# Optimization experiments

Hardware: AMD Instinct MI355X
Metric: run time of the kernel (lower is better)

The kernel has to match this reference:

```python
"""One inference step of a 1-layer hybrid decoder trunk.

Layer: adaLN(c) -> pre-RMSNorm -> ONE combined input projection whose columns feed two parallel token mixers:
  A) native sparse attention (NSA): shared QK-normed rotary queries, three branches with their own K/V
     (compressed blocks, top-k selected blocks gathered, sliding window), combined by per-head sigmoid gates;
  B) chunked causal spatial-gating MLP (gMLP): u * (tril(W_s) v_norm + b) per channel group within 128-chunks.
Each mixer output is multiplied by its own SiLU gate path, projected to D_MODEL, merged with per-channel
sigmoid gates (one per branch), passed through one output projection and added with the adaLN gate.

Inputs: x_prompt (BATCH, SEQ, D_MODEL); x_sample (DEC_BATCH, DEC_SEQ, D_MODEL);
  cache_k_cmp, cache_v_cmp, cache_k_slc, cache_v_slc: (DEPTH, N_POOL, PAGE_SIZE, N_KV, HEAD_DIM) paged K/V rows;
  cache_k_win, cache_v_win: (DEPTH, DEC_BATCH, min(WINDOW, PAST_LEN), N_KV, HEAD_DIM) window buffers;
  page_table (DEC_BATCH, N_PAGES) int32; c_prompt (BATCH, D_MODEL); c_sample (DEC_BATCH, D_MODEL); weights.
Returns (y_prompt (BATCH, SEQ, D_MODEL), y_sample (DEC_BATCH, DEC_SEQ, D_MODEL),
  p_k_cmp, p_v_cmp, p_k_slc, p_v_slc: (DEPTH, BATCH, SEQ, N_KV, HEAD_DIM) new prompt K/V rows,
  p_k_win, p_v_win: (DEPTH, BATCH, min(WINDOW, SEQ), N_KV, HEAD_DIM) prompt window buffers,
  s_k_cmp, s_v_cmp, s_k_slc, s_v_slc: (DEPTH, DEC_BATCH, DEC_SEQ, N_KV, HEAD_DIM) new sample K/V rows,
  s_k_win, s_v_win: (DEPTH, DEC_BATCH, min(WINDOW, PAST_LEN), N_KV, HEAD_DIM) updated window buffers,
  s_v_chunk: (DEPTH, DEC_BATCH, DEC_SEQ, WIDTH_B) normalised v rows opening the new 128-chunk).
"""
import jax, jax.numpy as jnp
from jax import lax
import numpy as np

D_MODEL = 1024
BATCH = 8
SEQ = 2048
DEPTH = 1
DEC_BATCH = 128
DEC_SEQ = 1
PAST_LEN = 2048
PAGE_SIZE = 128

HEAD_DIM = 64
N_HEADS = 8
N_KV = 2
GQA = N_HEADS // N_KV
WIDTH_A = N_HEADS * HEAD_DIM
KV_WIDTH = N_KV * HEAD_DIM
L_CMP = 32
L_SLC = 64
N_SEL = 8
WINDOW = 512
Q_BLOCK = 128
FORCE_BONUS = 1.0e4
ROPE_THETA = 10000.0
CHUNK = 128
N_GROUPS_B = 4
WIDTH_B = 512
GROUP_W_B = WIDTH_B // N_GROUPS_B
D_IN = WIDTH_A + 6 * KV_WIDTH + 3 * N_HEADS + WIDTH_A + 3 * WIDTH_B + 2 * D_MODEL
EPS = 1e-6
NEG = -1e30


def rms_norm(x, g):
    xf = x.astype(jnp.float32)
    y = xf * lax.rsqrt(jnp.mean(xf * xf, axis=-1, keepdims=True) + EPS)
    return (y * g.astype(jnp.float32)).astype(x.dtype)


def layer_norm(x, g, b):
    xf = x.astype(jnp.float32)
    mu = jnp.mean(xf, axis=-1, keepdims=True)
    var = jnp.mean(jnp.square(xf - mu), axis=-1, keepdims=True)
    y = (xf - mu) * lax.rsqrt(var + EPS) * g.astype(jnp.float32) + b.astype(jnp.float32)
    return y.astype(x.dtype)


def rope(x, pos):
    half = HEAD_DIM // 2
    inv = ROPE_THETA ** (-jnp.arange(half, dtype=jnp.float32) * 2.0 / HEAD_DIM)
    ang = pos.astype(jnp.float32)[:, None] * inv[None, :]
    shape = (pos.shape[0],) + (1,) * (x.ndim - 3) + (half,)
    cos, sin = jnp.cos(ang).reshape(shape), jnp.sin(ang).reshape(shape)
    xf = x.astype(jnp.float32)
    x1, x2 = xf[..., :half], xf[..., half:]
    return jnp.concatenate([x1 * cos - x2 * sin, x2 * cos + x1 * sin], axis=-1).astype(x.dtype)


def compress(rows, pos_emb, w):
    B, T = rows.shape[:2]
    blocks = rows.reshape(B, T // L_CMP, L_CMP, N_KV, HEAD_DIM)
    pooled = jnp.mean(blocks + pos_emb[:, None, :], axis=2)
    return pooled @ w


def nsa_core(q, qpos, kc, vc, ks, vs, kw, vw, kwpos):
    B, Tq = q.shape[:2]
    dt = q.dtype
    scale = HEAD_DIM ** -0.5
    qg = q.reshape(B, Tq, N_KV, GQA, HEAD_DIM)
    NC = kc.shape[1]
    cend = (jnp.arange(NC, dtype=jnp.int32) + 1) * L_CMP - 1
    mc = (cend[None, :] <= qpos[:, None])[None, :, None, None, :]
    s_c = jnp.einsum('bqgrd,bcgd->bqgrc', qg, kc).astype(jnp.float32) * scale
    p_c = jax.nn.softmax(jnp.where(mc, s_c, NEG), axis=-1) * mc
    o_c = jnp.einsum('bqgrc,bcgd->bqgrd', p_c.astype(dt), vc)
    NS = ks.shape[1] // L_SLC
    ratio = L_SLC // L_CMP
    imp = p_c.sum(axis=3).reshape(B, Tq, N_KV, NS, ratio).sum(axis=-1)
    blk = jnp.arange(NS, dtype=jnp.int32)
    qblk = qpos // L_SLC
    forced = ((blk[None, :] == 0) | (blk[None, :] == qblk[:, None])).astype(jnp.float32)
    causal_blk = blk[None, :] <= qblk[:, None]
    imp = jnp.where(causal_blk[None, :, None, :], imp + FORCE_BONUS * forced[None, :, None, :], NEG)
    n_sel = min(N_SEL, NS)
    _, idx = lax.top_k(imp, n_sel)
    ksb = ks.reshape(B, NS, L_SLC, N_KV, HEAD_DIM).transpose(0, 3, 1, 2, 4)
    vsb = vs.reshape(B, NS, L_SLC, N_KV, HEAD_DIM).transpose(0, 3, 1, 2, 4)
    idx_t = idx.transpose(0, 2, 1, 3)
    gather = jax.vmap(jax.vmap(lambda blocks, ids: blocks[ids]))
    k_sel = gather(ksb, idx_t)
    v_sel = gather(vsb, idx_t)
    s_s = jnp.einsum('bqgrd,bgqnld->bqgrnl', qg, k_sel).astype(jnp.float32) * scale
    kpos_s = idx_t[..., None] * L_SLC + jnp.arange(L_SLC, dtype=jnp.int32)
    m_s = (kpos_s <= qpos[None, None, :, None, None]).transpose(0, 2, 1, 3, 4)[:, :, :, None]
    s_s = jnp.where(m_s, s_s, NEG).reshape(B, Tq, N_KV, GQA, n_sel * L_SLC)
    p_s = jax.nn.softmax(s_s, axis=-1).reshape(B, Tq, N_KV, GQA, n_sel, L_SLC)
    o_s = jnp.einsum('bqgrnl,bgqnld->bqgrd', p_s.astype(dt), v_sel)
    m_w = ((kwpos[None, :] <= qpos[:, None]) & (kwpos[None, :] > qpos[:, None] - WINDOW)
           & (kwpos[None, :] >= 0))[None, :, None, None, :]
    s_w = jnp.einsum('bqgrd,bkgd->bqgrk', qg, kw).astype(jnp.float32) * scale
    p_w = jax.nn.softmax(jnp.where(m_w, s_w, NEG), axis=-1)
    o_w = jnp.einsum('bqgrk,bkgd->bqgrd', p_w.astype(dt), vw)
    shp = (B, Tq, N_HEADS, HEAD_DIM)
    return (o_c.reshape(shp), o_s.reshape(shp), o_w.reshape(shp))


def spatial_mix(vn, w_s, b_s):
    B, T, _ = vn.shape
    Lc = min(CHUNK, T)
    vc = vn.reshape(B, T // Lc, Lc, N_GROUPS_B, GROUP_W_B)
    ws = jnp.tril(w_s[:, :Lc, :Lc])
    s = jnp.einsum('gij,bcjgd->bcigd', ws, vc) + b_s[:, :Lc].T[None, None, :, :, None]
    return s.reshape(B, T, WIDTH_B)


def mixer_inputs(x, c, pos, w_ada, b_ada, norm_g, w_in, q_norm_g, k_norm_g, vnorm_g, vnorm_b):
    B, T, _ = x.shape
    mod = c @ w_ada + b_ada
    shift, scale, gate = jnp.split(mod, 3, axis=-1)
    h = rms_norm(x, norm_g) * (1.0 + scale[:, None]) + shift[:, None]
    proj = h @ w_in
    sizes = (WIDTH_A, 6 * KV_WIDTH, 3 * N_HEADS, WIDTH_A, WIDTH_B, WIDTH_B, WIDTH_B, D_MODEL, D_MODEL)
    cuts = [int(v) for v in np.cumsum(sizes)[:-1]]
    q, kv, nsa_g, z_a, u, v, z_b, g_a, g_b = jnp.split(proj, cuts, axis=-1)
    q = rope(rms_norm(q.reshape(B, T, N_HEADS, HEAD_DIM), q_norm_g), pos)
    kv = kv.reshape(B, T, 2, 3, N_KV, HEAD_DIM)
    keys = rope(rms_norm(kv[:, :, 0], k_norm_g), pos)
    vals = kv[:, :, 1]
    vn = layer_norm(v, vnorm_g, vnorm_b)
    return gate, q, keys, vals, nsa_g, z_a, u, vn, z_b, g_a, g_b


def mixer_output(x, gate, o_c, o_s, o_w, nsa_g, z_a, u, s_b, z_b, g_a, g_b, w_br_a, w_br_b, w_out):
    B, T, _ = x.shape
    gw = jax.nn.sigmoid(nsa_g).reshape(B, T, N_HEADS, 3, 1)
    o_a = gw[:, :, :, 0] * o_c + gw[:, :, :, 1] * o_s + gw[:, :, :, 2] * o_w
    a = (o_a.reshape(B, T, WIDTH_A) * jax.nn.silu(z_a)) @ w_br_a
    b = (u * s_b * jax.nn.silu(z_b)) @ w_br_b
    m = jax.nn.sigmoid(g_a) * a + jax.nn.sigmoid(g_b) * b
    return x + gate[:, None] * (m @ w_out)


def prompt_layer(x, c, lw):
    (w_ada, b_ada, norm_g, w_in, q_norm_g, k_norm_g, pe_k, pe_v, w_ck, w_cv,
     vnorm_g, vnorm_b, w_s, b_s, w_br_a, w_br_b, w_out) = lw
    B, S, _ = x.shape
    pos = jnp.arange(S, dtype=jnp.int32)
    gate, q, keys, vals, nsa_g, z_a, u, vn, z_b, g_a, g_b = mixer_inputs(
        x, c, pos, w_ada, b_ada, norm_g, w_in, q_norm_g, k_norm_g, vnorm_g, vnorm_b)
    k_cmp, k_slc, k_win = keys[:, :, 0], keys[:, :, 1], keys[:, :, 2]
    v_cmp, v_slc, v_win = vals[:, :, 0], vals[:, :, 1], vals[:, :, 2]
    kc = compress(k_cmp, pe_k, w_ck)
    vc = compress(v_cmp, pe_v, w_cv)
    pad = ((0, 0), (WINDOW, 0), (0, 0), (0, 0))
    kw_pad, vw_pad = jnp.pad(k_win, pad), jnp.pad(v_win, pad)
    band = WINDOW + Q_BLOCK

    def block(i):
        start = i * Q_BLOCK
        qb = lax.dynamic_slice_in_dim(q, start, Q_BLOCK, axis=1)
        qpos = start + jnp.arange(Q_BLOCK, dtype=jnp.int32)
        kwb = lax.dynamic_slice_in_dim(kw_pad, start, band, axis=1)
        vwb = lax.dynamic_slice_in_dim(vw_pad, start, band, axis=1)
        kwpos = start - WINDOW + jnp.arange(band, dtype=jnp.int32)
        return nsa_core(qb, qpos, kc, vc, k_slc, v_slc, kwb, vwb, kwpos)

    outs = lax.map(block, jnp.arange(S // Q_BLOCK, dtype=jnp.int32))
    o_c, o_s, o_w = [o.transpose(1, 0, 2, 3, 4).reshape(B, S, N_HEADS, HEAD_DIM) for o in outs]
    s_b = spatial_mix(vn, w_s, b_s)
    y = mixer_output(x, gate, o_c, o_s, o_w, nsa_g, z_a, u, s_b, z_b, g_a, g_b, w_br_a, w_br_b, w_out)
    wb = min(WINDOW, S)
    return y, (k_cmp, v_cmp, k_slc, v_slc, k_win[:, S - wb:], v_win[:, S - wb:])


def sample_layer(x, c, caches, page_table, lw):
    (w_ada, b_ada, norm_g, w_in, q_norm_g, k_norm_g, pe_k, pe_v, w_ck, w_cv,
     vnorm_g, vnorm_b, w_s, b_s, w_br_a, w_br_b, w_out) = lw
    cache_k_cmp, cache_v_cmp, cache_k_slc, cache_v_slc, cache_k_win, cache_v_win = caches
    B, T_new, _ = x.shape
    past = page_table.shape[1] * PAGE_SIZE
    pos = past + jnp.arange(T_new, dtype=jnp.int32)
    gate, q, keys, vals, nsa_g, z_a, u, vn, z_b, g_a, g_b = mixer_inputs(
        x, c, pos, w_ada, b_ada, norm_g, w_in, q_norm_g, k_norm_g, vnorm_g, vnorm_b)
    k_cmp, k_slc, k_win = keys[:, :, 0], keys[:, :, 1], keys[:, :, 2]
    v_cmp, v_slc, v_win = vals[:, :, 0], vals[:, :, 1], vals[:, :, 2]
    total = past + T_new
    t_pad = -(-total // L_SLC) * L_SLC

    def full_rows(pool, new):
        rows = pool[page_table].reshape(B, past, N_KV, HEAD_DIM).astype(new.dtype)
        tail = jnp.zeros((B, t_pad - total, N_KV, HEAD_DIM), new.dtype)
        return jnp.concatenate([rows, new, tail], axis=1)

    kc = compress(full_rows(cache_k_cmp, k_cmp), pe_k, w_ck)
    vc = compress(full_rows(cache_v_cmp, v_cmp), pe_v, w_cv)
    ks_full = full_rows(cache_k_slc, k_slc)
    vs_full = full_rows(cache_v_slc, v_slc)
    wb = cache_k_win.shape[1]
    kw = jnp.concatenate([cache_k_win.astype(k_win.dtype), k_win], axis=1)
    vw = jnp.concatenate([cache_v_win.astype(v_win.dtype), v_win], axis=1)
    kwpos = past - wb + jnp.arange(wb + T_new, dtype=jnp.int32)
    o_c, o_s, o_w = nsa_core(q, pos, kc, vc, ks_full, vs_full, kw, vw, kwpos)
    s_b = spatial_mix(vn, w_s, b_s)
    y = mixer_output(x, gate, o_c, o_s, o_w, nsa_g, z_a, u, s_b, z_b, g_a, g_b, w_br_a, w_br_b, w_out)
    return y, (k_cmp, v_cmp, k_slc, v_slc, kw[:, T_new:], vw[:, T_new:], vn)


def setup_inputs(seed: int = 0) -> dict:
    key = jax.random.key(seed)
    ks = jax.random.split(key, 28)
    n_pages = PAST_LEN // PAGE_SIZE
    n_pool = (DEC_BATCH * n_pages * 5) // 4
    wb = min(WINDOW, PAST_LEN)

    def nrm(k, shape, s=1.0):
        return jax.random.normal(k, shape, jnp.float32) * s

    page_table = jax.random.permutation(ks[0], n_pool)[: DEC_BATCH * n_pages]
    page_table = page_table.reshape(DEC_BATCH, n_pages).astype(jnp.int32)
    paged = (DEPTH, n_pool, PAGE_SIZE, N_KV, HEAD_DIM)
    win = (DEPTH, DEC_BATCH, wb, N_KV, HEAD_DIM)
    return {
        'x_prompt': nrm(ks[1], (BATCH, SEQ, D_MODEL)),
        'x_sample': nrm(ks[2], (DEC_BATCH, DEC_SEQ, D_MODEL)),
        'cache_k_cmp': nrm(ks[3], paged),
        'cache_v_cmp': nrm(ks[4], paged),
        'cache_k_slc': nrm(ks[5], paged),
        'cache_v_slc': nrm(ks[6], paged),
        'cache_k_win': nrm(ks[7], win),
        'cache_v_win': nrm(ks[8], win),
        'page_table': page_table,
        'c_prompt': nrm(ks[9], (BATCH, D_MODEL)),
        'c_sample': nrm(ks[10], (DEC_BATCH, D_MODEL)),
        'w_ada': nrm(ks[11], (DEPTH, D_MODEL, 3 * D_MODEL), 0.5 * D_MODEL ** -0.5),
        'b_ada': nrm(ks[12], (DEPTH, 3 * D_MODEL), 0.02),
        'norm_g': 1.0 + nrm(ks[13], (DEPTH, D_MODEL), 0.02),
        'w_in': nrm(ks[14], (DEPTH, D_MODEL, D_IN), D_MODEL ** -0.5),
        'q_norm_g': 1.0 + nrm(ks[15], (DEPTH, HEAD_DIM), 0.02),
        'k_norm_g': 1.0 + nrm(ks[16], (DEPTH, HEAD_DIM), 0.02),
        'cmp_pos_k': nrm(ks[17], (DEPTH, L_CMP, HEAD_DIM), 0.1),
        'cmp_pos_v': nrm(ks[18], (DEPTH, L_CMP, HEAD_DIM), 0.1),
        'w_cmp_k': nrm(ks[19], (DEPTH, HEAD_DIM, HEAD_DIM), HEAD_DIM ** -0.5),
        'w_cmp_v': nrm(ks[20], (DEPTH, HEAD_DIM, HEAD_DIM), HEAD_DIM ** -0.5),
        'vnorm_g': 1.0 + nrm(ks[21], (DEPTH, WIDTH_B), 0.02),
        'vnorm_b': nrm(ks[22], (DEPTH, WIDTH_B), 0.02),
        'w_s': nrm(ks[23], (DEPTH, N_GROUPS_B, CHUNK, CHUNK), CHUNK ** -0.5),
        'b_s': 1.0 + nrm(ks[24], (DEPTH, N_GROUPS_B, CHUNK), 0.02),
        'w_br_a': nrm(ks[25], (DEPTH, WIDTH_A, D_MODEL), WIDTH_A ** -0.5),
        'w_br_b': nrm(ks[26], (DEPTH, WIDTH_B, D_MODEL), WIDTH_B ** -0.5),
        'w_out': nrm(ks[27], (DEPTH, D_MODEL, D_MODEL), D_MODEL ** -0.5),
    }


def reference(x_prompt, x_sample, cache_k_cmp, cache_v_cmp, cache_k_slc, cache_v_slc,
              cache_k_win, cache_v_win, page_table, c_prompt, c_sample,
              w_ada, b_ada, norm_g, w_in, q_norm_g, k_norm_g, cmp_pos_k, cmp_pos_v,
              w_cmp_k, w_cmp_v, vnorm_g, vnorm_b, w_s, b_s, w_br_a, w_br_b, w_out):
    xp, xs = x_prompt, x_sample
    p_states, s_states = [], []
    for l in range(DEPTH):
        lw = (w_ada[l], b_ada[l], norm_g[l], w_in[l], q_norm_g[l], k_norm_g[l], cmp_pos_k[l],
              cmp_pos_v[l], w_cmp_k[l], w_cmp_v[l], vnorm_g[l], vnorm_b[l], w_s[l], b_s[l],
              w_br_a[l], w_br_b[l], w_out[l])
        xp, st_p = prompt_layer(xp, c_prompt, lw)
        caches = (cache_k_cmp[l], cache_v_cmp[l], cache_k_slc[l], cache_v_slc[l],
                  cache_k_win[l], cache_v_win[l])
        xs, st_s = sample_layer(xs, c_sample, caches, page_table, lw)
        p_states.append(st_p)
        s_states.append(st_s)
    p_k_cmp, p_v_cmp, p_k_slc, p_v_slc, p_k_win, p_v_win = [jnp.stack(z) for z in zip(*p_states)]
    s_k_cmp, s_v_cmp, s_k_slc, s_v_slc, s_k_win, s_v_win, s_v_chunk = [jnp.stack(z) for z in zip(*s_states)]
    return (xp, xs, p_k_cmp, p_v_cmp, p_k_slc, p_v_slc, p_k_win, p_v_win,
            s_k_cmp, s_v_cmp, s_k_slc, s_v_slc, s_k_win, s_v_win, s_v_chunk)
```

## Files before the change

### kernel.hip

```cpp
#include <hip/hip_runtime.h>
#include <hip/hip_cooperative_groups.h>
#include <cstdio>
#include <cstdint>
namespace cg = cooperative_groups;

#ifndef MK_N_LAUNCHES
#define MK_N_LAUNCHES 1
#endif
#define MK_REP0 1
#define MK_REP1 1
#define MK_REP2 1
#define MK_REP3 1
#define MK_REP4 1
#define MK_REP5 1
#define MK_REP6 1

#define LAS __attribute__((address_space(3)))
typedef unsigned short bf16_t;
typedef short bf16x8 __attribute__((ext_vector_type(8)));
typedef short bf16x4 __attribute__((ext_vector_type(4)));
typedef float f32x4 __attribute__((ext_vector_type(4)));
typedef float f32x2 __attribute__((ext_vector_type(2)));
typedef unsigned u32x4 __attribute__((ext_vector_type(4)));
typedef unsigned u32x2 __attribute__((ext_vector_type(2)));

constexpr int DM = 1024, SEQ = 2048, NBATCH = 8, MP = NBATCH * SEQ, NSB = 128, MTOT = MP + NSB, MPAD = 16640;
constexpr int NIN = 5632;
constexpr int LQ = 0, LK = 512, LV = 896, LZA = 1280, LU = 1792, LVB = 2304, LZB = 2816, LGA = 3328, LGB = 4352, LNSA = 5376;
constexpr float C2Q = 0.125f * 1.4426950408889634f;
constexpr float NEGBIG = -1e30f, MINIT = -1e29f;
constexpr size_t O_YP = 0, O_YS = 16777216, O_PKC = 16908288, O_PVC = 19005440, O_PKS = 21102592, O_PVS = 23199744, O_PKW = 25296896, O_PVW = 25821184,
                 O_SKC = 26345472, O_SVC = 26361856, O_SKS = 26378240, O_SVS = 26394624, O_SKW = 26411008, O_SVW = 34799616, O_SVCH = 43188224, O_END = 43253760;
constexpr size_t MiB = 1u << 20;
constexpr size_t WS_ROPE = 0, WS_MOD = 1 * MiB, WS_WTIN = 3 * MiB, WS_WTBR = 14 * MiB, WS_WTOUT = 16 * MiB, WS_TRIL = 18 * MiB, WS_KC = 18 * MiB + 512 * 1024, WS_VCT = WS_KC + 128 * 1024,
                 WS_KCS = 19 * MiB, WS_VCS = 23 * MiB, WS_VT = 27 * MiB, WS_H = 40 * MiB, WS_AB = 73 * MiB, WS_ACT = 106 * MiB, WS_GBUF = 285 * MiB, WS_END = 355 * MiB;
constexpr size_t WS_CTL = 768 * 1024, CTL_BYTES = 16384;
constexpr int LDS_BYTES = 151552, LDS_XB = LDS_BYTES - 64;
constexpr int LDS_EPI = 131072, EPI_PITCH = 144, EPI_WAVE = 16 * EPI_PITCH;
static_assert(LDS_EPI + 8 * EPI_WAVE <= LDS_XB - 64, "epilogue staging");

struct Params { const float* in[28]; float* out; unsigned char* ws; int ph_lo, ph_hi; };

__device__ __forceinline__ unsigned f2bf(float f) { unsigned u = __builtin_bit_cast(unsigned, f); return (u + 0x7fffu + ((u >> 16) & 1u)) >> 16; }
__device__ __forceinline__ unsigned cvt_pk_bf16(float lo, float hi);
__device__ __forceinline__ unsigned pk2(float lo, float hi) { return cvt_pk_bf16(lo, hi); }
__device__ __forceinline__ float bf2f(unsigned b) { return __builtin_bit_cast(float, (b & 0xffffu) << 16); }
typedef __bf16 bf16x2_t __attribute__((ext_vector_type(2)));
__device__ __forceinline__ unsigned cvt_pk_bf16(float lo, float hi) { const f32x2 v = {lo, hi}; const bf16x2_t b = __builtin_convertvector(v, bf16x2_t); return __builtin_bit_cast(unsigned, b); }
__device__ __forceinline__ void stage_store_rows(LAS unsigned char* sw, int lane, int fr, int fq, const u32x2 (&w)[2][2], bf16_t* dst0, size_t pitch, int nrows) {
#pragma unroll
    for (int bj = 0; bj < 2; ++bj)
#pragma unroll
        for (int n = 0; n < 2; ++n) *(LAS u32x2*)(sw + fr * EPI_PITCH + (32 * bj + 16 * n + 4 * fq) * 2) = w[bj][n];
    const int r = lane >> 3, ch = lane & 7;
    const u32x4 v0 = *(const LAS u32x4*)(sw + r * EPI_PITCH + ch * 16), v1 = *(const LAS u32x4*)(sw + (r + 8) * EPI_PITCH + ch * 16);
    if (r < nrows) *(u32x4*)(dst0 + (size_t)r * pitch + ch * 8) = v0;
    if (r + 8 < nrows) *(u32x4*)(dst0 + (size_t)(r + 8) * pitch + ch * 8) = v1;
}
__device__ __forceinline__ float sigmoidf_(float x) { return __builtin_amdgcn_rcpf(1.0f + __builtin_amdgcn_exp2f(x * -1.4426950408889634f)); }
__device__ __forceinline__ float wave_sum(float v) {
#pragma unroll
    for (int o = 1; o < 64; o <<= 1) v += __shfl_xor(v, o);
    return v;
}
__device__ __forceinline__ float wave_max(float v) {
#pragma unroll
    for (int o = 1; o < 64; o <<= 1) v = fmaxf(v, __shfl_xor(v, o));
    return v;
}
__device__ __forceinline__ float row0_bcast(float m) {
    const unsigned u = __builtin_bit_cast(unsigned, m);
    const unsigned a = __builtin_amdgcn_permlane16_swap(u, u, false, false)[0];
    return __builtin_bit_cast(float, __builtin_amdgcn_permlane32_swap(a, a, false, false)[0]);
}
__device__ __forceinline__ void unpack4(u32x2 w, float (&f)[4]) { f[0] = bf2f(w.x); f[1] = bf2f(w.x >> 16); f[2] = bf2f(w.y); f[3] = bf2f(w.y >> 16); }

namespace pg8 {
constexpr int BM = 256, BK = 64, HALF = 128, HTB = HALF * BK * 2, STAGE_BYTES = 8 * HTB, NXCD = 8, WGM = 8;
__host__ __device__ __forceinline__ int lds_byte(int r, int c) { const int st = (r >> 4) * 2 + (c >> 5), rr = r & 15, cc = c & 31, ob = rr * 64 + cc * 2; return st * 1024 + (ob ^ (((ob >> 9) & 1) << 5)); }
__host__ __device__ __forceinline__ void stage_rc(int b, int& R, int& C) { const int st = b / 1024, sb = b % 1024, swz = sb ^ (((sb >> 9) & 1) << 5); R = (st >> 1) * 16 + swz / 64; C = (st & 1) * 32 + (swz % 64) / 2; }

struct Unit { int pm, pn, kofs, keep; };
struct Gemm { const bf16_t* A; const bf16_t* Bt; int lda, ldb, K; };

struct StaticOrder {
    int nM, nN, nwg, G, c;
    __device__ void init(int nM_, int nN_, int G_, int c_) { nM = nM_; nN = nN_; nwg = nM * nN; G = G_; c = c_; }
    __device__ bool tile(int i, int& pm, int& pn) const {
        const long L = (long)i * G + c; if (L >= nwg) return false;
        int wgid = (int)L; { const int q = nwg / NXCD, r = nwg % NXCD, xcd = wgid % NXCD, off = wgid / NXCD; wgid = (xcd < r ? xcd * (q + 1) : r * (q + 1) + (xcd - r) * q) + off; }
        const int nig = WGM * nN, gid = wgid / nig, fm = gid * WGM, gsz = (nM - fm) < WGM ? (nM - fm) : WGM;
        pm = fm + ((wgid % nig) % gsz); pn = (wgid % nig) / gsz; return true;
    }
    __device__ bool next(int i, Unit& u) const { u.kofs = 0; u.keep = 0; return tile(i, u.pm, u.pn); }
};
struct PairOrder {
    StaticOrder S;
    __device__ bool next(int i, Unit& u) const { u.kofs = (i & 1) * 512; u.keep = (i & 1) ? 0 : 1; return S.tile(i >> 1, u.pm, u.pn); }
};

template <class Epi, class Sched>
__device__ __forceinline__ void gemm_phase(LAS unsigned char* lds, const Gemm g, const Sched& S, const Epi& E) {
    const int tid = threadIdx.x, wid = __builtin_amdgcn_readfirstlane(tid >> 6), lane = tid & 63, wr = wid >> 2, wc = wid & 3, fr = lane & 15, fq = lane >> 4;
    const int nt = g.K / BK;
    unsigned voffA[2], voffB[2];
#pragma unroll
    for (int i = 0; i < 2; ++i) { int R, C; stage_rc(tid * 16 + i * 8192, R, C); voffA[i] = (unsigned)(R * g.lda + C) * 2u; voffB[i] = (unsigned)(R * g.ldb + C) * 2u; }
    const size_t kstep = (size_t)(BK * 2);
    const size_t hstepA = (size_t)HALF * g.lda * 2, hstepB = (size_t)HALF * g.ldb * 2, tstepA = 2 * hstepA, tstepB = 2 * hstepB;
    const unsigned ldsw = (unsigned)wid * 1024u;
    const int aoff = lds_byte(wr * 64 + fr, fq * 8), boff = lds_byte(wc * 32 + fr, fq * 8);
#define PG8_SA(b, h) (((b) * 2 + (h)) * HTB)
#define PG8_SB(b, h) ((4 + (b) * 2 + (h)) * HTB)
#define PG8_STAGE(bufoff, gbase, voff) do { _Pragma("unroll") for (int _i = 0; _i < 2; ++_i) \
        __builtin_amdgcn_global_load_lds((const unsigned*)((const char*)(gbase) + (voff)[_i]), (LAS unsigned*)(lds + (bufoff) + ldsw + _i * 8192), 16, 0, 0); } while (0)
#define PG8_LDA(dst, b, h) do { _Pragma("unroll") for (int m = 0; m < 4; ++m) _Pragma("unroll") for (int k = 0; k < 2; ++k) dst[m][k] = *(const LAS bf16x8*)(lds + PG8_SA(b, h) + aoff + m * 2048 + k * 1024); } while (0)
#define PG8_LDB(dst, b, h) do { _Pragma("unroll") for (int n = 0; n < 2; ++n) _Pragma("unroll") for (int k = 0; k < 2; ++k) dst[n][k] = *(const LAS bf16x8*)(lds + PG8_SB(b, h) + boff + n * 2048 + k * 1024); } while (0)
#define PG8_MMA(ai, bj, At, Bt) do { __builtin_amdgcn_s_setprio(1); _Pragma("unroll") for (int m = 0; m < 4; ++m) _Pragma("unroll") for (int n = 0; n < 2; ++n) _Pragma("unroll") for (int k = 0; k < 2; ++k) \
        acc[ai][bj][m][n] = __builtin_amdgcn_mfma_f32_16x16x32_bf16(Bt[n][k], At[m][k], acc[ai][bj][m][n], 0, 0, 0); __builtin_amdgcn_s_setprio(0); } while (0)
#define PG8_WAIT_V(n) asm volatile("s_waitcnt vmcnt(" #n ")" ::: "memory")
#define PG8_WAIT_L(n) asm volatile("s_waitcnt lgkmcnt(" #n ")" ::: "memory")
#define PG8_BAR __builtin_amdgcn_s_barrier()
#define PG8_SCHED __builtin_amdgcn_sched_barrier(0)
    Unit cur, nxt; int ui = 0;
    if (!S.next(0, cur)) return;
    f32x4 acc[2][2][4][2];
#pragma unroll
    for (int a = 0; a < 2; ++a)
#pragma unroll
        for (int b = 0; b < 2; ++b)
#pragma unroll
            for (int m = 0; m < 4; ++m)
#pragma unroll
                for (int n = 0; n < 2; ++n) acc[a][b][m][n] = (f32x4){0.f, 0.f, 0.f, 0.f};
    bf16x8 At[4][2], B0[2][2], B1[2][2];
    const char* cA = (const char*)g.A + (size_t)cur.pm * tstepA + (size_t)cur.kofs * 2; const char* cB = (const char*)g.Bt + (size_t)cur.pn * tstepB + (size_t)cur.kofs * 2;
    PG8_STAGE(PG8_SB(0, 0), cB, voffB); PG8_STAGE(PG8_SB(0, 1), cB + hstepB, voffB); PG8_STAGE(PG8_SA(0, 0), cA, voffA); PG8_STAGE(PG8_SA(0, 1), cA + hstepA, voffA);
    if (wr == 1) PG8_BAR;
    PG8_WAIT_V(2); PG8_BAR;
    PG8_STAGE(PG8_SB(1, 0), cB + kstep, voffB); PG8_STAGE(PG8_SA(1, 0), cA + kstep, voffA); PG8_STAGE(PG8_SB(1, 1), cB + hstepB + kstep, voffB);
    PG8_WAIT_V(6); PG8_BAR;
    for (;;) {
        const bool has_next = S.next(ui + 1, nxt);
        const char* nA = has_next ? (const char*)g.A + (size_t)nxt.pm * tstepA + (size_t)nxt.kofs * 2 : cA; const char* nB = has_next ? (const char*)g.Bt + (size_t)nxt.pn * tstepB + (size_t)nxt.kofs * 2 : cB;
        for (int t = 0; t < nt; t += 2) {
            const bool last = (t == nt - 2);
            const char* a1 = cA + (size_t)(t + 1) * kstep;
            const char* a2 = last ? nA : cA + (size_t)(t + 2) * kstep; const char* b2 = last ? nB : cB + (size_t)(t + 2) * kstep;
            const char* a3 = a2 + kstep; const char* b3 = b2 + kstep;
            PG8_LDB(B0, 0, 0); PG8_LDB(B1, 0, 1); PG8_SCHED; PG8_LDA(At, 0, 0); PG8_STAGE(PG8_SA(1, 1), a1 + hstepA, voffA);
            PG8_WAIT_V(8); PG8_WAIT_L(0); PG8_BAR; PG8_MMA(0, 0, At, B0); PG8_MMA(0, 1, At, B1); PG8_BAR; PG8_SCHED;
            PG8_LDA(At, 0, 1); PG8_STAGE(PG8_SB(0, 0), b2, voffB); PG8_STAGE(PG8_SB(0, 1), b2 + hstepB, voffB); PG8_STAGE(PG8_SA(0, 0), a2, voffA);
            PG8_WAIT_V(8); PG8_WAIT_L(0); PG8_BAR; PG8_MMA(1, 0, At, B0); PG8_MMA(1, 1, At, B1); PG8_BAR; PG8_SCHED;
            PG8_LDB(B0, 1, 0); PG8_LDB(B1, 1, 1); PG8_SCHED; PG8_LDA(At, 1, 0); PG8_STAGE(PG8_SA(0, 1), a2 + hstepA, voffA);
            PG8_WAIT_V(8); PG8_WAIT_L(0); PG8_BAR; PG8_MMA(0, 0, At, B0); PG8_MMA(0, 1, At, B1); PG8_BAR; PG8_SCHED;
            PG8_LDA(At, 1, 1); PG8_STAGE(PG8_SB(1, 0), b3, voffB); PG8_STAGE(PG8_SB(1, 1), b3 + hstepB, voffB); PG8_STAGE(PG8_SA(1, 0), a3, voffA);
            PG8_WAIT_V(8); PG8_WAIT_L(0); PG8_BAR; PG8_MMA(1, 0, At, B0); PG8_MMA(1, 1, At, B1); PG8_BAR; PG8_SCHED;
        }
        if (wr == 0) PG8_BAR;
        E(acc, cur, wr, wc, fr, fq);
        if (!has_next) break;
        if (!cur.keep) {
#pragma unroll
            for (int a = 0; a < 2; ++a)
#pragma unroll
                for (int b = 0; b < 2; ++b)
#pragma unroll
                    for (int m = 0; m < 4; ++m)
#pragma unroll
                        for (int n = 0; n < 2; ++n) acc[a][b][m][n] = (f32x4){0.f, 0.f, 0.f, 0.f};
        }
        cur = nxt; cA = nA; cB = nB; ++ui;
        if (wr == 1) PG8_BAR;
    }
    PG8_WAIT_V(0);
    PG8_BAR;
#undef PG8_SA
#undef PG8_SB
#undef PG8_STAGE
#undef PG8_LDA
#undef PG8_LDB
#undef PG8_MMA
#undef PG8_WAIT_V
#undef PG8_WAIT_L
#undef PG8_BAR
#undef PG8_SCHED
}
}

struct EpiInProj {
    bf16_t* ACT; bf16_t* VT; bf16_t* GB; float* out; const float* qng; const float* kng; const float* rope; LAS unsigned char* stg;
    __device__ __forceinline__ void operator()(f32x4 (&acc)[2][2][4][2], const pg8::Unit& u, int wr, int wc, int fr, int fq) const {
        const int pn = u.pn;
        int type = 0, slot = 0;
        if (pn < 2) { type = 1; slot = 4 * pn + wc; }
        else if (pn == 2 || (pn == 3 && wc < 2)) { type = 2; slot = 4 * (pn - 2) + wc; }
        else if (pn == 3 || pn == 4) { type = 3; slot = 4 * (pn - 3) + wc - 2; }
        const int rbase = u.pm * 256 + wr * 64 + fr;
        if (type == 1 || type == 2) {
            const float* gn = (type == 1) ? qng : kng;
            f32x4 g4[2][2];
#pragma unroll
            for (int bj = 0; bj < 2; ++bj)
#pragma unroll
                for (int n = 0; n < 2; ++n) g4[bj][n] = *(const f32x4*)(gn + 32 * bj + 16 * n + 4 * fq);
            const int br = slot >> 1, kvh = slot & 1;
#pragma unroll
            for (int ai = 0; ai < 2; ++ai)
#pragma unroll
                for (int m = 0; m < 4; ++m) {
                    const int row = rbase + ai * 128 + m * 16;
                    float ss = 0.f;
#pragma unroll
                    for (int bj = 0; bj < 2; ++bj)
#pragma unroll
                        for (int n = 0; n < 2; ++n) { const f32x4 v = acc[ai][bj][m][n]; ss += (v[0] * v[0] + v[1] * v[1]) + (v[2] * v[2] + v[3] * v[3]); }
                    ss += __shfl_xor(ss, 16); ss += __shfl_xor(ss, 32);
                    const float rinv = __builtin_amdgcn_rsqf(ss * (1.0f / 64.0f) + 1e-6f);
                    const int pos = (row < MP) ? (row & (SEQ - 1)) : SEQ;
                    const bool live = row < MTOT;
                    long obase = -1;
                    if (type == 2 && live) {
                        if (row < MP) {
                            const int t = row & (SEQ - 1), b = row >> 11;
                            if (br == 0) obase = (long)O_PKC + (long)row * 128 + kvh * 64;
                            else if (br == 1) obase = (long)O_PKS + (long)row * 128 + kvh * 64;
                            else if (t >= 1536) obase = (long)O_PKW + ((long)(b * 512 + t - 1536) * 2 + kvh) * 64;
                        } else {
                            const int sb = row - MP;
                            if (br == 0) obase = (long)O_SKC + sb * 128 + kvh * 64;
                            else if (br == 1) obase = (long)O_SKS + sb * 128 + kvh * 64;
                            else obase = (long)O_SKW + ((long)(sb * 512 + 511) * 2 + kvh) * 64;
                        }
                    }
                    u32x2 wst[2][2];
#pragma unroll
                    for (int n = 0; n < 2; ++n) {
                        const f32x4 cs0 = *(const f32x4*)(rope + ((size_t)pos * 32 + 16 * n + 4 * fq) * 2);
                        const f32x4 cs1 = *(const f32x4*)(rope + ((size_t)pos * 32 + 16 * n + 4 * fq) * 2 + 4);
                        const float cc[4] = {cs0[0], cs0[2], cs1[0], cs1[2]}, sn[4] = {cs0[1], cs0[3], cs1[1], cs1[3]};
                        f32x4 o0, o1;
#pragma unroll
                        for (int j = 0; j < 4; ++j) {
                            const float y0 = acc[ai][0][m][n][j] * rinv * g4[0][n][j], y1 = acc[ai][1][m][n][j] * rinv * g4[1][n][j];
                            o0[j] = y0 * cc[j] - y1 * sn[j]; o1[j] = y1 * cc[j] + y0 * sn[j];
                        }
                        const float qs = (type == 1) ? C2Q : 1.0f;
                        wst[0][n].x = cvt_pk_bf16(o0[0] * qs, o0[1] * qs); wst[0][n].y = cvt_pk_bf16(o0[2] * qs, o0[3] * qs); wst[1][n].x = cvt_pk_bf16(o1[0] * qs, o1[1] * qs); wst[1][n].y = cvt_pk_bf16(o1[2] * qs, o1[3] * qs);
                        if (type == 2 && obase >= 0) { const int dcol = 16 * n + 4 * fq; *(f32x4*)(out + obase + dcol) = o0; *(f32x4*)(out + obase + 32 + dcol) = o1; }
                    }
                    { const int row0 = row - fr; stage_store_rows(stg + (wr * 4 + wc) * EPI_WAVE, fq * 16 + fr, fr, fq, wst, ACT + (size_t)row0 * NIN + ((type == 1) ? LQ : LK) + 64 * slot, NIN, MTOT - row0); }
                }
        } else if (type == 3) {
            const int br = slot >> 1, kvh = slot & 1;
#pragma unroll
            for (int ai = 0; ai < 2; ++ai)
#pragma unroll
                for (int m = 0; m < 4; ++m) {
                    const int row = rbase + ai * 128 + m * 16;
                    if (row < MTOT) {
                        long obase = -1;
                        if (row < MP) {
                            const int t = row & (SEQ - 1), b = row >> 11;
                            if (br == 0) obase = (long)O_PVC + (long)row * 128 + kvh * 64;
                            else if (br == 1) obase = (long)O_PVS + (long)row * 128 + kvh * 64;
                            else if (t >= 1536) obase = (long)O_PVW + ((long)(b * 512 + t - 1536) * 2 + kvh) * 64;
                            bf16_t* vt = VT + ((size_t)(b * 6 + slot) * 64) * SEQ + t;
#pragma unroll
                            for (int bj = 0; bj < 2; ++bj)
#pragma unroll
                                for (int n = 0; n < 2; ++n)
#pragma unroll
                                    for (int j = 0; j < 4; ++j) vt[(size_t)(32 * bj + 16 * n + 4 * fq + j) * SEQ] = (bf16_t)f2bf(acc[ai][bj][m][n][j]);
                        } else {
                            const int sb = row - MP;
                            if (br == 0) obase = (long)O_SVC + sb * 128 + kvh * 64;
                            else if (br == 1) obase = (long)O_SVS + sb * 128 + kvh * 64;
                            else obase = (long)O_SVW + ((long)(sb * 512 + 511) * 2 + kvh) * 64;
                        }
                        if (obase >= 0) {
#pragma unroll
                            for (int bj = 0; bj < 2; ++bj)
#pragma unroll
                                for (int n = 0; n < 2; ++n) *(f32x4*)(out + obase + 32 * bj + 16 * n + 4 * fq) = acc[ai][bj][m][n];
                        }
                    }
                }
        } else if (pn >= 13 && pn <= 20) {
            bf16_t* gp = GB + ((size_t)((u.pm * 8 + (pn - 13)) * 8 + wr * 4 + wc) * 32) * 256 + (size_t)(fq * 16 + fr) * 4;
#pragma unroll
            for (int ai = 0; ai < 2; ++ai)
#pragma unroll
                for (int m = 0; m < 4; ++m)
#pragma unroll
                    for (int bj = 0; bj < 2; ++bj)
#pragma unroll
                        for (int n = 0; n < 2; ++n) {
                            const f32x4 v = acc[ai][bj][m][n];
                            u32x2 w; w.x = cvt_pk_bf16(sigmoidf_(v[0]), sigmoidf_(v[1])); w.y = cvt_pk_bf16(sigmoidf_(v[2]), sigmoidf_(v[3]));
                            *(u32x2*)(gp + (size_t)(((ai * 4 + m) * 2 + bj) * 2 + n) * 256) = w;
                        }
        } else {
            const int mode = (pn <= 6) ? 1 : (pn <= 10) ? 0 : (pn <= 12) ? 1 : 2;
            LAS unsigned char* sw = stg + (wr * 4 + wc) * EPI_WAVE; const int lane = fq * 16 + fr;
#pragma unroll
            for (int ai = 0; ai < 2; ++ai)
#pragma unroll
                for (int m = 0; m < 4; ++m) {
                    const int row0 = u.pm * 256 + wr * 64 + ai * 128 + m * 16;
                    u32x2 w[2][2];
#pragma unroll
                    for (int bj = 0; bj < 2; ++bj)
#pragma unroll
                        for (int n = 0; n < 2; ++n) {
                            f32x4 v = acc[ai][bj][m][n];
#pragma unroll
                            for (int j = 0; j < 4; ++j) { const float sg = sigmoidf_(v[j]); v[j] = (mode == 0) ? v[j] : (mode == 1) ? v[j] * sg : sg; }
                            w[bj][n].x = cvt_pk_bf16(v[0], v[1]); w[bj][n].y = cvt_pk_bf16(v[2], v[3]);
                        }
                    stage_store_rows(sw, lane, fr, fq, w, ACT + (size_t)row0 * NIN + 256 * pn + 64 * wc, NIN, MTOT - row0);
                }
        }
    }
};

struct EpiMix {
    const bf16_t* GB; bf16_t* M;
    __device__ __forceinline__ void operator()(f32x4 (&acc)[2][2][4][2], const pg8::Unit& u, int wr, int wc, int fr, int fq) const {
        const int rbase = u.pm * 256 + wr * 64 + fr, cbase = u.pn * 256 + 64 * wc + 4 * fq;
        const bf16_t* ga = GB + ((size_t)((u.pm * 8 + u.pn) * 8 + wr * 4 + wc) * 32) * 256 + (size_t)(fq * 16 + fr) * 4;
        const bf16_t* gb = ga + (size_t)4 * 8 * 32 * 256;
#pragma unroll
        for (int ai = 0; ai < 2; ++ai) {
            u32x2 gsb[16], gsa[16];
#pragma unroll
            for (int f = 0; f < 16; ++f) { gsb[f] = *(const u32x2*)(gb + (ai * 16 + f) * 256); if (u.keep) gsa[f] = *(const u32x2*)(ga + (ai * 16 + f) * 256); }
#pragma unroll
            for (int m = 0; m < 4; ++m) {
                const int row = rbase + ai * 128 + m * 16;
#pragma unroll
                for (int bj = 0; bj < 2; ++bj)
#pragma unroll
                    for (int n = 0; n < 2; ++n) {
                        const int f = (m * 2 + bj) * 2 + n;
                        float sb[4]; unpack4(gsb[f], sb);
                        if (u.keep) {
                            float sa[4]; unpack4(gsa[f], sa);
#pragma unroll
                            for (int j = 0; j < 4; ++j) acc[ai][bj][m][n][j] *= sa[j] * __builtin_amdgcn_rcpf(sb[j]);
                        } else if (row < MP) {
                            const f32x4 v = acc[ai][bj][m][n];
                            u32x2 w; w.x = cvt_pk_bf16(v[0] * sb[0], v[1] * sb[1]); w.y = cvt_pk_bf16(v[2] * sb[2], v[3] * sb[3]);
                            *(u32x2*)(M + (size_t)row * DM + cbase + 32 * bj + 16 * n) = w;
                        }
                    }
            }
        }
    }
};

struct EpiOut {
    const float* xp; const float* xs; const float* MOD; float* out;
    __device__ __forceinline__ void operator()(f32x4 (&acc)[2][2][4][2], const pg8::Unit& u, int wr, int wc, int fr, int fq) const {
        const int rbase = u.pm * 256 + wr * 64 + fr, cbase = u.pn * 256 + wc * 32 + 4 * fq;
        const float* gr = MOD + (size_t)(rbase >> 11) * 3072 + 2048;
        f32x4 gv[2][2];
#pragma unroll
        for (int bj = 0; bj < 2; ++bj)
#pragma unroll
            for (int n = 0; n < 2; ++n) gv[bj][n] = *(const f32x4*)(gr + cbase + 128 * bj + 16 * n);
#pragma unroll
        for (int ai = 0; ai < 2; ++ai) {
            f32x4 xv[4][2][2];
#pragma unroll
            for (int m = 0; m < 4; ++m)
#pragma unroll
                for (int bj = 0; bj < 2; ++bj)
#pragma unroll
                    for (int n = 0; n < 2; ++n) xv[m][bj][n] = __builtin_nontemporal_load((const f32x4*)(xp + (size_t)(rbase + ai * 128 + m * 16) * DM + cbase + 128 * bj + 16 * n));
#pragma unroll
            for (int m = 0; m < 4; ++m)
#pragma unroll
                for (int bj = 0; bj < 2; ++bj)
#pragma unroll
                    for (int n = 0; n < 2; ++n)
                        __builtin_nontemporal_store(xv[m][bj][n] + gv[bj][n] * acc[ai][bj][m][n], (f32x4*)(out + O_YP + (size_t)(rbase + ai * 128 + m * 16) * DM + cbase + 128 * bj + 16 * n));
        }
    }
};

__device__ __forceinline__ void transpose_item(const float* src, int src_ld, int nvalid, bf16_t* dst, int dst_ld, LAS float* scr, int lane) {
    float tv[64];
    const int cc = lane & 31, ccl = cc < nvalid ? cc : 0;
#pragma unroll
    for (int i = 0; i < 64; ++i) tv[i] = src[(size_t)(2 * i + (lane >> 5)) * src_ld + ccl];
#pragma unroll
    for (int hf = 0; hf < 2; ++hf) {
#pragma unroll
        for (int i = 0; i < 32; ++i) scr[(2 * i + (lane >> 5)) * 33 + cc] = (cc < nvalid) ? tv[32 * hf + i] : 0.f;
        asm volatile("s_waitcnt lgkmcnt(0)" ::: "memory");
        const int c = lane & 7;
#pragma unroll
        for (int j = 0; j < 4; ++j) { const int n = (lane >> 3) + 8 * j; const LAS float* sp = scr + (8 * c) * 33 + n;
            u32x4 o; o.x = pk2(sp[0 * 33], sp[1 * 33]); o.y = pk2(sp[2 * 33], sp[3 * 33]); o.z = pk2(sp[4 * 33], sp[5 * 33]); o.w = pk2(sp[6 * 33], sp[7 * 33]);
            *(u32x4*)(dst + (size_t)n * dst_ld + 64 * hf + 8 * c) = o; }
        asm volatile("s_waitcnt lgkmcnt(0)" ::: "memory");
    }
}

__device__ __forceinline__ void pool_item(const Params& P, LAS float* scr, int it, int lane_in) {
    int lane = lane_in; asm volatile("" : "+v"(lane));
    unsigned char* ws = P.ws;
    const int sb = it >> 5, pg = (it >> 1) & 15, which = it & 1;
    const int page = ((const int*)P.in[8])[sb * 16 + pg];
    const float* src = P.in[2 + which] + (size_t)page * 128 * 128;
    const float* pe = P.in[17 + which]; const float* w = P.in[19 + which];
    const int d0 = (2 * lane) & 63;
    float p0 = 0.f, p1 = 0.f;
#pragma unroll 8
    for (int r = 0; r < 32; ++r) { const f32x2 v = *(const f32x2*)(pe + r * 64 + d0); p0 += v[0]; p1 += v[1]; }
#pragma unroll
    for (int cb = 0; cb < 4; ++cb) {
        f32x2 v[32];
#pragma unroll
        for (int r = 0; r < 32; ++r) v[r] = __builtin_nontemporal_load((const f32x2*)(src + (size_t)(cb * 32 + r) * 128 + 2 * lane));
        float s0 = 0.f, s1 = 0.f;
#pragma unroll
        for (int r = 0; r < 32; ++r) { s0 += v[r][0]; s1 += v[r][1]; }
        scr[d0 * 8 + cb * 2 + (lane >> 5)] = (s0 + p0) * (1.0f / 32.0f); scr[(d0 + 1) * 8 + cb * 2 + (lane >> 5)] = (s1 + p1) * (1.0f / 32.0f);
    }
    asm volatile("s_waitcnt lgkmcnt(0)" ::: "memory");
    float a[8];
#pragma unroll
    for (int q = 0; q < 8; ++q) a[q] = 0.f;
#pragma unroll 8
    for (int d = 0; d < 64; ++d) { const float wv = w[d * 64 + lane]; const f32x4 pa = *(const LAS f32x4*)(scr + d * 8), pb = *(const LAS f32x4*)(scr + d * 8 + 4);
        a[0] += pa[0] * wv; a[1] += pa[1] * wv; a[2] += pa[2] * wv; a[3] += pa[3] * wv; a[4] += pb[0] * wv; a[5] += pb[1] * wv; a[6] += pb[2] * wv; a[7] += pb[3] * wv; }
    float* dst = (float*)(ws + (which ? WS_VCS : WS_KCS));
#pragma unroll
    for (int q = 0; q < 8; ++q) dst[((size_t)(sb * 2 + (q & 1)) * 64 + 4 * pg + (q >> 1)) * 64 + lane] = a[q];
    asm volatile("s_waitcnt lgkmcnt(0)" ::: "memory");

}

__device__ __forceinline__ void p0_prologue(const Params& P, LAS unsigned char* lds, int gw, int NGW, int lane_p, int wave, int gtid, int NT) {
    unsigned char* ws = P.ws;
    LAS float* scr = (LAS float*)(lds + wave * 16384);
    constexpr int I_MOD = 9 * 48, I_WIN = 8 * 176, I_WBR = 8 * 32, I_WOUT = 8 * 32, I_POOL = NSB * 16 * 2;
    constexpr int POOL_P0 = 1616 + 776;
    constexpr int I_TOTAL = I_MOD + I_WIN + I_WBR + I_WOUT + I_POOL;
    constexpr int I_TR = I_WIN + I_WBR + I_WOUT;
    const bool modw = gw < I_MOD; const int io = gw - I_MOD;
    static_assert(I_TR == 1920 && I_POOL == 4096 && I_MOD == 432 && POOL_P0 == 1616 + 776, "the deal below is written for these counts and a 2048-wave grid");
    for (int stp = 0;; ++stp) {
        int it;
        if (NGW != 2048) { it = gw + stp * NGW; if (it >= I_MOD + I_TR + POOL_P0) break; }
        else if (modw) { if (stp == 0) it = gw; else break; }
        else {
            const int j = io - 776;
            const int nT = (io < 776) ? 1 : (j < 304 ? 2 : 1), nP = (io < 776) ? 2 : 1;
            if (stp >= nT + nP) break;
            if (stp < nT) it = I_MOD + ((io < 776) ? io : (stp == 0 ? 776 + j : 1616 + j));
            else it = I_MOD + I_TR + (stp - nT == 0 ? io : 1616 + io);
        }
        int lane = lane_p; asm volatile("" : "+v"(lane));
        if (it < I_MOD) {
            const int mt = it / 48, ng = it % 48, lr = lane & 15, kq = lane >> 4;
            int arow_i = 16 * mt + lr; if (arow_i > 135) arow_i = 135;
            const float* arow = ((arow_i < 8) ? P.in[9] + (size_t)arow_i * DM : P.in[10] + (size_t)(arow_i - 8) * DM) + 4 * kq;
            const float* bp = P.in[11] + (size_t)(4 * kq) * 3072 + 64 * ng + 4 * lr;
            f32x4 macc[4];
#pragma unroll
            for (int nt = 0; nt < 4; ++nt) macc[nt] = (f32x4){0.f, 0.f, 0.f, 0.f};
            f32x4 a0[4], b0[16], a1[4], b1[16];
#define MOD_LOAD(A_, B_, k0) do { _Pragma("unroll") for (int j = 0; j < 4; ++j) { A_[j] = *(const f32x4*)(arow + (k0) + 16 * j); \
                _Pragma("unroll") for (int e = 0; e < 4; ++e) B_[4 * j + e] = *(const f32x4*)(bp + (size_t)((k0) + 16 * j + e) * 3072); } } while (0)
#define MOD_MMA(A_, B_) do { _Pragma("unroll") for (int j = 0; j < 4; ++j) _Pragma("unroll") for (int e = 0; e < 4; ++e) _Pragma("unroll") for (int nt = 0; nt < 4; ++nt) \
                macc[nt] = __builtin_amdgcn_mfma_f32_16x16x4f32(A_[j][e], B_[4 * j + e][nt], macc[nt], 0, 0, 0); } while (0)
            MOD_LOAD(a0, b0, 0);
            for (int k0 = 0; k0 < DM; k0 += 128) {
                MOD_LOAD(a1, b1, k0 + 64);
                __builtin_amdgcn_sched_barrier(0);
                MOD_MMA(a0, b0);
                __builtin_amdgcn_sched_barrier(0);
                if (k0 + 128 < DM) MOD_LOAD(a0, b0, k0 + 128);
                __builtin_amdgcn_sched_barrier(0);
                MOD_MMA(a1, b1);
                __builtin_amdgcn_sched_barrier(0);
            }
#undef MOD_LOAD
#undef MOD_MMA
            float* MOD = (float*)(ws + WS_MOD);
            const f32x4 bb = *(const f32x4*)(P.in[12] + 64 * ng + 4 * lr);
#pragma unroll
            for (int r = 0; r < 4; ++r) { const int row = 16 * mt + 4 * kq + r;
                if (row < 136) *(f32x4*)(MOD + (size_t)row * 3072 + 64 * ng + 4 * lr) = (f32x4){macc[0][r] + bb[0], macc[1][r] + bb[1], macc[2][r] + bb[2], macc[3][r] + bb[3]}; }
            continue;
        }
        it -= I_MOD;
        if (it < I_WIN) {
            const int kb = it / 176, nb = it % 176;
            const int pn = nb >> 3, bj = (nb >> 2) & 1, wc = nb & 3;
            const int L0 = 256 * pn + 64 * wc + 32 * bj;
            int srcc, nvalid;
            if (L0 < 1280) { srcc = L0; nvalid = 32; } else if (L0 < LNSA) { srcc = L0 + 24; nvalid = 32; } else if (L0 == LNSA) { srcc = 1280; nvalid = 24; } else { srcc = 0; nvalid = 0; }
            transpose_item(P.in[14] + (size_t)(128 * kb) * 5400 + srcc, 5400, nvalid, (bf16_t*)(ws + WS_WTIN) + (size_t)(32 * nb) * DM + 128 * kb, DM, scr, lane);
            continue;
        }
        it -= I_WIN;
        if (it < I_WBR) {
            const int kb = it / 32, nb = it % 32;
            const float* src = (kb < 4) ? P.in[25] + (size_t)(128 * kb) * DM : P.in[26] + (size_t)(128 * (kb - 4)) * DM;
            const int L0 = 256 * (nb >> 3) + 64 * (nb & 3) + 32 * ((nb >> 2) & 1);
            transpose_item(src + L0, DM, 32, (bf16_t*)(ws + WS_WTBR) + (size_t)(32 * nb) * DM + 128 * kb, DM, scr, lane);
            continue;
        }
        it -= I_WBR;
        if (it < I_WOUT) {
            const int kb = it / 32, nb = it % 32;
            transpose_item(P.in[27] + (size_t)(128 * kb) * DM + 32 * nb, DM, 32, (bf16_t*)(ws + WS_WTOUT) + (size_t)(32 * nb) * DM + 128 * kb, DM, scr, lane);
            continue;
        }
        it -= I_WOUT;
        pool_item(P, scr, it, lane);
    }
    float* rope = (float*)(ws + WS_ROPE);
    for (int i = gtid; i < 2049 * 32; i += NT) {
        const int pos = i >> 5, k = i & 31;
        double invd = 1.0;
        for (int q = 0; q < k; ++q) invd *= 0.7498942093324559;
        const float ang = (float)pos * (float)invd;
        const double rev = (double)ang * 0.15915494309189535;
        const float fr = (float)(rev - __builtin_rint(rev));
        rope[2 * i] = __builtin_amdgcn_cosf(fr); rope[2 * i + 1] = __builtin_amdgcn_sinf(fr);
    }
    bf16_t* tril = (bf16_t*)(ws + WS_TRIL);
    for (int i = gtid; i < 4 * 128 * 128; i += NT) { const int r = (i >> 7) & 127, cidx = i & 127; tril[i] = (cidx <= r) ? (bf16_t)f2bf(P.in[23][i]) : (bf16_t)0; }
    for (int tk = blockIdx.x; tk < 2 * NSB * 2; tk += gridDim.x) {
        const int w2 = tk >> 8, sb = (tk >> 1) & 127, half = tk & 1;
        const f32x4* src = (const f32x4*)P.in[6 + w2] + (size_t)sb * 512 * 32 + 32 + half * 8176; f32x4* dst = (f32x4*)(P.out + (w2 ? O_SVW : O_SKW)) + (size_t)sb * 512 * 32 + half * 8176;
        f32x4 cv[16];
#pragma unroll
        for (int u = 0; u < 16; ++u) { const int i = threadIdx.x + 512 * u; if (i < 8176) cv[u] = __builtin_nontemporal_load(src + i); }
#pragma unroll
        for (int u = 0; u < 16; ++u) { const int i = threadIdx.x + 512 * u; if (i < 8176) __builtin_nontemporal_store(cv[u], dst + i); }
    }
}

__device__ __forceinline__ void p1_hrows(const Params& P, int gw, int NGW, int lane) {
    const float* MOD = (const float*)(P.ws + WS_MOD); bf16_t* H = (bf16_t*)(P.ws + WS_H); const float* ng = P.in[13];
    for (int row0 = gw; row0 < MPAD; row0 += 4 * NGW) {
        f32x4 v[4][4];
#pragma unroll
        for (int q = 0; q < 4; ++q) { const int row = row0 + q * NGW; const int rr = row < MTOT ? row : 0;
            const float* xr = (rr < MP) ? P.in[0] + (size_t)rr * DM : P.in[1] + (size_t)(rr - MP) * DM;
#pragma unroll
            for (int j = 0; j < 4; ++j) v[q][j] = __builtin_nontemporal_load((const f32x4*)xr + lane + 64 * j); }
#pragma unroll
        for (int q = 0; q < 4; ++q) {
            const int row = row0 + q * NGW;
            if (row >= MPAD) break;
            unsigned long long* o8 = (unsigned long long*)(H + (size_t)row * DM) + lane;
            if (row >= MTOT) {
#pragma unroll
                for (int j = 0; j < 4; ++j) o8[64 * j] = 0ull;
                continue; }
            const float* md = (row < MP) ? MOD + (size_t)(row >> 11) * 3072 : MOD + (size_t)(8 + row - MP) * 3072;
            float s = 0.f;
#pragma unroll
            for (int j = 0; j < 4; ++j) s += (v[q][j][0] * v[q][j][0] + v[q][j][1] * v[q][j][1]) + (v[q][j][2] * v[q][j][2] + v[q][j][3] * v[q][j][3]);
            const float rstd = rsqrtf(wave_sum(s) * (1.0f / DM) + 1e-6f);
#pragma unroll
            for (int j = 0; j < 4; ++j) {
                const int col = 4 * lane + 256 * j;
                const f32x4 g = *(const f32x4*)(ng + col), sh = *(const f32x4*)(md + col), sc = *(const f32x4*)(md + 1024 + col);
                const f32x4 h = (v[q][j] * rstd) * g * (sc + 1.0f) + sh;
                o8[64 * j] = (unsigned long long)pk2(h[0], h[1]) | ((unsigned long long)pk2(h[2], h[3]) << 32);
            }
        }
    }
}

__device__ __forceinline__ void p3_compress(const Params& P, LAS unsigned char* lds, int gw, int NGW, int lane, int wave) {
    LAS float* scr = (LAS float*)(lds + wave * 1024);
    for (int it = gw; it < NBATCH * 64 * 2 * 2; it += NGW) {
        const int b = it >> 8, c = (it >> 2) & 63, kvh = (it >> 1) & 1, which = it & 1;
        const float* src = P.out + (which ? O_PVC : O_PKC) + ((size_t)(b * SEQ + 32 * c) * 2 + kvh) * 64;
        const float* pe = P.in[17 + which]; const float* w = P.in[19 + which];
        float s = 0.f;
#pragma unroll
        for (int r = 0; r < 32; ++r) s += src[(size_t)r * 128 + lane] + pe[r * 64 + lane];
        scr[lane] = s * (1.0f / 32.0f);
        asm volatile("s_waitcnt lgkmcnt(0)" ::: "memory");
        float a = 0.f;
#pragma unroll 8
        for (int d = 0; d < 64; ++d) a += scr[d] * w[d * 64 + lane];
        if (which == 0) ((bf16_t*)(P.ws + WS_KC))[((size_t)(b * 64 + c) * 2 + kvh) * 64 + lane] = (bf16_t)f2bf(a);
        else ((bf16_t*)(P.ws + WS_VCT))[((size_t)(b * 2 + kvh) * 64 + lane) * 64 + c] = (bf16_t)f2bf(a);
        asm volatile("s_waitcnt lgkmcnt(0)" ::: "memory");
    }
}

constexpr int A_TILE = 32768, A_IMP = 3 * A_TILE, A_IMPS = A_IMP + 8 * 32 * 33 * 4, A_SEL = A_IMPS + 2 * 32 * 33 * 4;
static_assert(A_SEL + 256 <= LDS_XB, "attention LDS map");
#define ATT_BAR() do { asm volatile("s_waitcnt lgkmcnt(0)" ::: "memory"); __builtin_amdgcn_s_barrier(); asm volatile("" ::: "memory"); } while (0)

struct TileSrc { const bf16_t* kb; const bf16_t* v0; const bf16_t* v1; unsigned kpitch, vpitch; };
__device__ __forceinline__ TileSrc attn_tile_src(const Params& P, int b, int T, int n_slc, int lo) {
    TileSrc s;
    if (T == 0) { s.kb = (const bf16_t*)(P.ws + WS_KC) + (size_t)b * 64 * 128; s.v0 = (const bf16_t*)(P.ws + WS_VCT) + (size_t)(b * 2) * 4096; s.v1 = s.v0 + 4096; s.kpitch = 128; s.vpitch = 64; }
    else {
        const bool slc = T <= n_slc; const int j = slc ? T - 1 : lo + (T - 1 - n_slc), br = slc ? 1 : 2;
        s.kb = (const bf16_t*)(P.ws + WS_ACT) + ((size_t)b * SEQ + 64 * j) * NIN + LK + 128 * br;
        s.v0 = (const bf16_t*)(P.ws + WS_VT) + ((size_t)(b * 6 + 2 * br) * 64) * SEQ + 64 * j; s.v1 = s.v0 + (size_t)64 * SEQ; s.kpitch = NIN; s.vpitch = SEQ;
    }
    return s;
}
__device__ __forceinline__ void attn_dma(LAS unsigned char* buf, const TileSrc& s, int wave, int lane_in) {
    int lane = lane_in; asm volatile("" : "+v"(lane));
    const int r = 8 * wave + (lane >> 3), ch = (lane & 7) ^ (lane >> 3);
#pragma unroll
    for (int i = 0; i < 2; ++i) {
        __builtin_amdgcn_global_load_lds((const unsigned*)(s.kb + (size_t)r * s.kpitch + i * 64 + ch * 8), (LAS unsigned*)(buf + (wave + 8 * i) * 1024), 16, 0, 0);
        __builtin_amdgcn_global_load_lds((const unsigned*)((i ? s.v1 : s.v0) + (size_t)r * s.vpitch + ch * 8), (LAS unsigned*)(buf + 16384 + (wave + 8 * i) * 1024), 16, 0, 0);
    }
}

constexpr float ATT_M0 = -30.f, ATT_THR = 12.f;
template <int MODE>
__device__ __forceinline__ void attn_tile(const LAS unsigned char* Kg, const LAS unsigned char* Vg, const bf16x8 (&qf)[2][2], f32x4 (&O)[4][2], float (&mrun)[2], float (&lrun)[2], f32x4 (&s)[2][4],
                                          int lane_in, int kbase, const int (&qpos)[2], const float (&cinit)[2], bool emask) {
    int lane = lane_in; asm volatile("" : "+v"(lane));
    const int lr = lane & 15, grp = lane >> 4, sw = lr & 7;
    const float c0[2] = {cinit[0] - mrun[0], cinit[1] - mrun[1]};
#pragma unroll
    for (int kt = 0; kt < 4; ++kt) {
        const bf16x8 k0 = *(const LAS bf16x8*)(Kg + (16 * kt + lr) * 128 + ((grp ^ sw) << 4));
        const bf16x8 k1 = *(const LAS bf16x8*)(Kg + (16 * kt + lr) * 128 + (((4 + grp) ^ sw) << 4));
#pragma unroll
        for (int qt = 0; qt < 2; ++qt) {
            const f32x4 a = __builtin_amdgcn_mfma_f32_16x16x32_bf16(k0, qf[qt][0], (f32x4){c0[qt], c0[qt], c0[qt], c0[qt]}, 0, 0, 0);
            s[qt][kt] = __builtin_amdgcn_mfma_f32_16x16x32_bf16(k1, qf[qt][1], a, 0, 0, 0);
        }
    }
    bf16x8 vf[2][4];
#pragma unroll
    for (int c2 = 0; c2 < 2; ++c2)
#pragma unroll
        for (int dt = 0; dt < 4; ++dt) {
            const LAS unsigned char* vr = Vg + (16 * dt + lr) * 128 + 8 * (grp & 1);
            const u32x2 lo = *(const LAS u32x2*)(vr + (((4 * c2 + (grp >> 1)) ^ sw) << 4));
            const u32x2 hi = *(const LAS u32x2*)(vr + (((4 * c2 + 2 + (grp >> 1)) ^ sw) << 4));
            const u32x4 vv = {lo.x, lo.y, hi.x, hi.y};
            vf[c2][dt] = __builtin_bit_cast(bf16x8, vv);
        }
    if (emask) {
#pragma unroll
        for (int qt = 0; qt < 2; ++qt)
#pragma unroll
            for (int kt = 0; kt < 4; ++kt)
#pragma unroll
                for (int r = 0; r < 4; ++r) {
                    const int key = 16 * kt + 4 * grp + r;
                    bool valid;
                    if (MODE == 0) valid = key < ((qpos[qt] + 1) >> 5);
                    else if (MODE == 1) valid = (kbase + key <= qpos[qt]);
                    else { const int kp = kbase + key; valid = (kp <= qpos[qt]) && (kp > qpos[qt] - 512); }
                    s[qt][kt][r] = valid ? s[qt][kt][r] : NEGBIG;
                }
    }
    float mx[2];
#pragma unroll
    for (int qt = 0; qt < 2; ++qt) {
#define FMX(a, b) __builtin_amdgcn_fmed3f((a), (b), __builtin_inff())
        float m0 = FMX(FMX(s[qt][0][0], s[qt][0][1]), FMX(s[qt][0][2], s[qt][0][3]));
#pragma unroll
        for (int kt = 1; kt < 4; ++kt) m0 = FMX(m0, FMX(FMX(s[qt][kt][0], s[qt][kt][1]), FMX(s[qt][kt][2], s[qt][kt][3])));
        mx[qt] = row0_bcast(m0);
#undef FMX
    }
    if (__any((int)(fmaxf(mx[0], mx[1]) > ATT_THR))) {
#pragma unroll
        for (int qt = 0; qt < 2; ++qt) {
            const float delta = fmaxf(mx[qt], 0.f), f = __builtin_amdgcn_exp2f(-delta);
            mrun[qt] += delta; lrun[qt] *= f;
#pragma unroll
            for (int dt = 0; dt < 4; ++dt) O[dt][qt] *= f;
#pragma unroll
            for (int kt = 0; kt < 4; ++kt) s[qt][kt] -= delta;
        }
    }
#pragma unroll
    for (int qt = 0; qt < 2; ++qt) {
        float ls = 0.f;
#pragma unroll
        for (int kt = 0; kt < 4; ++kt)
#pragma unroll
            for (int r = 0; r < 4; ++r) { const float p = __builtin_amdgcn_exp2f(s[qt][kt][r]); s[qt][kt][r] = p; ls += p; }
        lrun[qt] += ls;
#pragma unroll
        for (int c2 = 0; c2 < 2; ++c2) {
            u32x4 w; w.x = cvt_pk_bf16(s[qt][2 * c2][0], s[qt][2 * c2][1]); w.y = cvt_pk_bf16(s[qt][2 * c2][2], s[qt][2 * c2][3]);
            w.z = cvt_pk_bf16(s[qt][2 * c2 + 1][0], s[qt][2 * c2 + 1][1]); w.w = cvt_pk_bf16(s[qt][2 * c2 + 1][2], s[qt][2 * c2 + 1][3]);
            const bf16x8 pf = __builtin_bit_cast(bf16x8, w);
#pragma unroll
            for (int dt = 0; dt < 4; ++dt) O[dt][qt] = __builtin_amdgcn_mfma_f32_16x16x32_bf16(vf[c2][dt], pf, O[dt][qt], 0, 0, 0);
        }
    }
}

__device__ __forceinline__ void attn_unit(const Params& P, LAS unsigned char* lds, int b, int qb32, int tid, int lane, int wave) {
    asm volatile("" : "+v"(tid), "+v"(lane));
    const bf16_t* ACT = (const bf16_t*)(P.ws + WS_ACT); bf16_t* AB = (bf16_t*)(P.ws + WS_AB);
    const int lr = lane & 15, grp = lane >> 4, g = wave >> 2;
    const int t0 = 32 * qb32, qblk = t0 >> 6; const size_t row0 = (size_t)b * SEQ + t0;
    const int n_slc = qblk + 1, lo = (t0 - 511 > 0) ? ((t0 - 511) >> 6) : 0, NT = 1 + n_slc + (qblk - lo + 1);
    LAS float* IMP = (LAS float*)(lds + A_IMP); LAS float* IMPS = (LAS float*)(lds + A_IMPS); LAS unsigned* SEL = (LAS unsigned*)(lds + A_SEL);
    bf16x8 qf[2][2]; int qpos[2]; float gate[2][3];
#pragma unroll
    for (int qt = 0; qt < 2; ++qt) {
        const size_t row = row0 + 16 * qt + lr; qpos[qt] = t0 + 16 * qt + lr;
#pragma unroll
        for (int ks = 0; ks < 2; ++ks) qf[qt][ks] = *(const bf16x8*)(ACT + row * NIN + LQ + 64 * wave + 32 * ks + 8 * grp);
#pragma unroll
        for (int br = 0; br < 3; ++br) gate[qt][br] = bf2f(ACT[row * NIN + LNSA + 3 * wave + br]);
    }
    f32x4 O[4][2], OA[4][2], s[2][4]; float mrun[2], lrun[2]; unsigned selm[2] = {0u, 0u};
#pragma unroll
    for (int dt = 0; dt < 4; ++dt)
#pragma unroll
        for (int qt = 0; qt < 2; ++qt) { O[dt][qt] = (f32x4){0.f, 0.f, 0.f, 0.f}; OA[dt][qt] = (f32x4){0.f, 0.f, 0.f, 0.f}; }
    mrun[0] = mrun[1] = ATT_M0; lrun[0] = lrun[1] = 0.f;
#define ATT_FINISH(br) do { _Pragma("unroll") for (int qt = 0; qt < 2; ++qt) { float lt = lrun[qt]; lt += __shfl_xor(lt, 16); lt += __shfl_xor(lt, 32); \
        const float f = (lt > 0.f) ? gate[qt][br] / lt : 0.f; _Pragma("unroll") for (int dt = 0; dt < 4; ++dt) { OA[dt][qt] += O[dt][qt] * f; O[dt][qt] = (f32x4){0.f, 0.f, 0.f, 0.f}; } \
        mrun[qt] = ATT_M0; lrun[qt] = 0.f; } } while (0)
    const float czero[2] = {0.f, 0.f};
    ATT_BAR();
    { const TileSrc s0 = attn_tile_src(P, b, 0, n_slc, lo); attn_dma(lds, s0, wave, lane); }
    { const TileSrc s1 = attn_tile_src(P, b, 1, n_slc, lo); attn_dma(lds + A_TILE, s1, wave, lane); }
    asm volatile("s_waitcnt vmcnt(4)" ::: "memory");
    ATT_BAR();
    { const TileSrc s2 = attn_tile_src(P, b, 2, n_slc, lo); attn_dma(lds + 2 * A_TILE, s2, wave, lane); }
    {
        attn_tile<0>(lds + g * 8192, lds + 16384 + g * 8192, qf, O, mrun, lrun, s, lane, 0, qpos, czero, true);
#pragma unroll
        for (int qt = 0; qt < 2; ++qt) {
            float lt = lrun[qt]; lt += __shfl_xor(lt, 16); lt += __shfl_xor(lt, 32);
            const float inv = (lt > 0.f) ? 1.0f / lt : 0.f;
#pragma unroll
            for (int kt = 0; kt < 4; ++kt)
#pragma unroll
                for (int rr = 0; rr < 2; ++rr) IMP[(wave * 32 + 16 * qt + lr) * 33 + 8 * kt + 2 * grp + rr] = (s[qt][kt][2 * rr] + s[qt][kt][2 * rr + 1]) * inv;
        }
        ATT_FINISH(0);
        ATT_BAR();
        for (int i = tid; i < 2 * 32 * 32; i += 512) { const int gg = i >> 10, q = (i >> 5) & 31, j = i & 31;
            IMPS[(gg * 32 + q) * 33 + j] = (IMP[((4 * gg + 0) * 32 + q) * 33 + j] + IMP[((4 * gg + 1) * 32 + q) * 33 + j]) + (IMP[((4 * gg + 2) * 32 + q) * 33 + j] + IMP[((4 * gg + 3) * 32 + q) * 33 + j]); }
        ATT_BAR();
        if (tid < 64) {
            const int gg = tid >> 5, q = tid & 31;
            unsigned mask = 1u | (1u << qblk);
            if (qblk - 1 <= 6) mask = (qblk >= 31) ? 0xffffffffu : ((2u << qblk) - 1u);
            else {
                const LAS float* v = IMPS + (gg * 32 + q) * 33;
                for (int pick = 0; pick < 6; ++pick) { float best = -1.f; int bi = 1;
                    for (int j = 1; j < qblk; ++j) { const float x = v[j]; if (!((mask >> j) & 1u) && x > best) { best = x; bi = j; } }
                    mask |= 1u << bi; }
            }
            SEL[gg * 32 + q] = mask;
        }
        asm volatile("s_waitcnt vmcnt(4)" ::: "memory");
        ATT_BAR();
        selm[0] = SEL[g * 32 + lr]; selm[1] = SEL[g * 32 + 16 + lr];
    }
    int cur = 1, nxt = 0;
    for (int T = 1; T < NT; ++T) {
        const bool more = T + 2 < NT;
        if (more) { const TileSrc sn = attn_tile_src(P, b, T + 2, n_slc, lo); attn_dma(lds + nxt * A_TILE, sn, wave, lane); }
        const LAS unsigned char* Kg = lds + cur * A_TILE + g * 8192; const LAS unsigned char* Vg = Kg + 16384;
        if (T <= n_slc) {
            const int jb = T - 1;
            const float cin[2] = {((selm[0] >> jb) & 1u) ? 0.f : NEGBIG, ((selm[1] >> jb) & 1u) ? 0.f : NEGBIG};
            attn_tile<1>(Kg, Vg, qf, O, mrun, lrun, s, lane, 64 * jb, qpos, cin, jb == qblk);
            if (T == n_slc) ATT_FINISH(1);
        } else {
            const int jt = lo + (T - 1 - n_slc);
            const bool em = (64 * jt + 63 > t0) || (64 * jt <= t0 + 31 - 512);
            attn_tile<2>(Kg, Vg, qf, O, mrun, lrun, s, lane, 64 * jt, qpos, czero, em);
            if (T == NT - 1) ATT_FINISH(2);
        }
        if (more) asm volatile("s_waitcnt vmcnt(4)" ::: "memory"); else asm volatile("s_waitcnt vmcnt(0)" ::: "memory");
        ATT_BAR();
        cur = (cur == 2) ? 0 : cur + 1; nxt = (nxt == 2) ? 0 : nxt + 1;
    }
#undef ATT_FINISH
#pragma unroll
    for (int qt = 0; qt < 2; ++qt) {
        const size_t row = row0 + 16 * qt + lr;
#pragma unroll
        for (int dt = 0; dt < 4; ++dt) {
            const int col = 64 * wave + 16 * dt + 4 * grp;
            float za[4]; unpack4(*(const u32x2*)(ACT + row * NIN + LZA + col), za);
            u32x2 w; w.x = cvt_pk_bf16(OA[dt][qt][0] * za[0], OA[dt][qt][1] * za[1]); w.y = cvt_pk_bf16(OA[dt][qt][2] * za[2], OA[dt][qt][3] * za[3]);
            *(u32x2*)(AB + row * DM + col) = w;
        }
    }
}

constexpr int G_ST = 0, G_VNT = 1024, VPITCH = 136;
__device__ __forceinline__ void gmlp_unit(const Params& P, LAS unsigned char* lds, int b, int ch, int gp, int tid, int lane, int wave) {
    asm volatile("" : "+v"(tid), "+v"(lane));
    const bf16_t* ACT = (const bf16_t*)(P.ws + WS_ACT); bf16_t* AB = (bf16_t*)(P.ws + WS_AB);
    LAS f32x2* ST = (LAS f32x2*)(lds + G_ST); LAS bf16_t* Vnt = (LAS bf16_t*)(lds + G_VNT);
    const size_t R0 = (size_t)b * SEQ + 128 * ch;
    __syncthreads();
    {
        u32x4 raw[16];
#pragma unroll
        for (int i = 0; i < 16; ++i) raw[i] = *(const u32x4*)(ACT + (R0 + wave + 8 * i) * NIN + LVB + 8 * lane);
#pragma unroll
        for (int i = 0; i < 16; ++i) {
            float f[8]; f[0] = bf2f(raw[i].x); f[1] = bf2f(raw[i].x >> 16); f[2] = bf2f(raw[i].y); f[3] = bf2f(raw[i].y >> 16); f[4] = bf2f(raw[i].z); f[5] = bf2f(raw[i].z >> 16); f[6] = bf2f(raw[i].w); f[7] = bf2f(raw[i].w >> 16);
            float sm = 0.f, sq = 0.f;
#pragma unroll
            for (int e = 0; e < 8; ++e) { sm += f[e]; sq += f[e] * f[e]; }
#pragma unroll
            for (int o = 1; o < 64; o <<= 1) { sm += __shfl_xor(sm, o); sq += __shfl_xor(sq, o); }
            const float mean = sm * (1.0f / 512.0f), var = fmaxf(sq * (1.0f / 512.0f) - mean * mean, 0.f);
            if (lane == 0) ST[wave + 8 * i] = (f32x2){mean, rsqrtf(var + 1e-6f)};
        }
    }
    __syncthreads();
    {
        const float* vg = P.in[21] + 256 * gp; const float* vb = P.in[22] + 256 * gp;
        u32x4 raw[4][2];
#pragma unroll
        for (int i = 0; i < 4; ++i) { const int idx = tid + 512 * i, j2 = idx & 63, chn = idx >> 6;
#pragma unroll
            for (int h2 = 0; h2 < 2; ++h2) raw[i][h2] = *(const u32x4*)(ACT + (R0 + 2 * j2 + h2) * NIN + LVB + 256 * gp + 8 * chn); }
#pragma unroll
        for (int i = 0; i < 4; ++i) {
            const int idx = tid + 512 * i, j2 = idx & 63, chn = idx >> 6;
            const f32x2 st0 = ST[2 * j2], st1 = ST[2 * j2 + 1];
            const unsigned w0[4] = {raw[i][0].x, raw[i][0].y, raw[i][0].z, raw[i][0].w}, w1[4] = {raw[i][1].x, raw[i][1].y, raw[i][1].z, raw[i][1].w};
#pragma unroll
            for (int e = 0; e < 8; ++e) { const int d = 8 * chn + e;
                const float a = bf2f(w0[e >> 1] >> (16 * (e & 1))), b2 = bf2f(w1[e >> 1] >> (16 * (e & 1)));
                *(LAS unsigned*)(Vnt + d * VPITCH + 2 * j2) = cvt_pk_bf16((a - st0[0]) * st0[1] * vg[d] + vb[d], (b2 - st1[0]) * st1[1] * vg[d] + vb[d]); }
        }
    }
    __syncthreads();
    const int lr = lane & 15, grp = lane >> 4, g = 2 * gp + (wave >> 2);
    const bf16_t* tril = (const bf16_t*)(P.ws + WS_TRIL) + (size_t)g * 128 * 128;
    f32x4 acc[2][8];
#pragma unroll
    for (int t2 = 0; t2 < 2; ++t2)
#pragma unroll
        for (int it = 0; it < 8; ++it) acc[t2][it] = (f32x4){0.f, 0.f, 0.f, 0.f};
#pragma unroll
    for (int ks = 0; ks < 4; ++ks) {
        const bf16x8 af0 = *(const LAS bf16x8*)(Vnt + (32 * wave + lr) * VPITCH + 32 * ks + 8 * grp);
        const bf16x8 af1 = *(const LAS bf16x8*)(Vnt + (32 * wave + 16 + lr) * VPITCH + 32 * ks + 8 * grp);
#pragma unroll
        for (int it = 0; it < 8; ++it) {
            if ((it >> 1) >= ks) { const bf16x8 bfr = *(const bf16x8*)(tril + (size_t)(16 * it + lr) * 128 + 32 * ks + 8 * grp);
                acc[0][it] = __builtin_amdgcn_mfma_f32_16x16x32_bf16(af0, bfr, acc[0][it], 0, 0, 0); acc[1][it] = __builtin_amdgcn_mfma_f32_16x16x32_bf16(af1, bfr, acc[1][it], 0, 0, 0); }
        }
    }
    const float* bs = P.in[24] + 128 * g;
#pragma unroll
    for (int it = 0; it < 8; ++it) {
        const int i = 16 * it + lr; const size_t row = R0 + i;
        const float bsi = bs[i];
#pragma unroll
        for (int t2 = 0; t2 < 2; ++t2) {
            const int d0 = 256 * gp + 32 * wave + 16 * t2 + 4 * grp;
            float uu[4], zb[4]; unpack4(*(const u32x2*)(ACT + row * NIN + LU + d0), uu); unpack4(*(const u32x2*)(ACT + row * NIN + LZB + d0), zb);
            u32x2 w; w.x = cvt_pk_bf16(uu[0] * (acc[t2][it][0] + bsi) * zb[0], uu[1] * (acc[t2][it][1] + bsi) * zb[1]); w.y = cvt_pk_bf16(uu[2] * (acc[t2][it][2] + bsi) * zb[2], uu[3] * (acc[t2][it][3] + bsi) * zb[3]);
            *(u32x2*)(AB + row * DM + 512 + d0) = w;
        }
    }
}

__device__ __forceinline__ void stile(const float* kb, const float* vb, int stride, int kmin, const f32x4 (&q4)[4], float (&m)[4], float (&l)[4], f32x4 (&o4)[4], float (&pout)[4], int lane_in) {
    int lane = lane_in; asm volatile("" : "+v"(lane));
    const int li = lane & 15, gq = lane >> 4;
    __builtin_amdgcn_sched_barrier(0);
    const float* kl = kb + (size_t)(gq * stride + 4 * li); const float* vl = vb + (size_t)(gq * stride + 4 * li);
    f32x4 kreg[16], vreg[16];
#pragma unroll
    for (int i = 0; i < 16; ++i) kreg[i] = __builtin_nontemporal_load((const f32x4*)(kl + (size_t)(4 * i) * stride));
#pragma unroll
    for (int i = 0; i < 16; ++i) vreg[i] = __builtin_nontemporal_load((const f32x4*)(vl + (size_t)(4 * i) * stride));
    float sc[4];
#pragma unroll
    for (int h = 0; h < 4; ++h) {
        float v[16], w8[8], w4[4], w2[2];
#pragma unroll
        for (int i = 0; i < 16; ++i) v[i] = (kreg[i][0] * q4[h][0] + kreg[i][1] * q4[h][1]) + (kreg[i][2] * q4[h][2] + kreg[i][3] * q4[h][3]);
#pragma unroll
        for (int t = 0; t < 8; ++t) { const float snd = (li & 8) ? v[t] : v[t + 8], kp = (li & 8) ? v[t + 8] : v[t]; w8[t] = kp + __shfl_xor(snd, 8); }
#pragma unroll
        for (int t = 0; t < 4; ++t) { const float snd = (li & 4) ? w8[t] : w8[t + 4], kp = (li & 4) ? w8[t + 4] : w8[t]; w4[t] = kp + __shfl_xor(snd, 4); }
#pragma unroll
        for (int t = 0; t < 2; ++t) { const float snd = (li & 2) ? w4[t] : w4[t + 2], kp = (li & 2) ? w4[t + 2] : w4[t]; w2[t] = kp + __shfl_xor(snd, 2); }
        { const float snd = (li & 1) ? w2[0] : w2[1], kp = (li & 1) ? w2[1] : w2[0]; sc[h] = kp + __shfl_xor(snd, 1); }
        __builtin_amdgcn_sched_barrier(0);
    }
    const bool valid = (4 * li + gq) >= kmin;
#pragma unroll
    for (int h = 0; h < 4; ++h) {
        const float sv = valid ? sc[h] : NEGBIG;
        const float mnew = fmaxf(m[h], wave_max(sv));
        const float alpha = __builtin_amdgcn_exp2f(m[h] - mnew), p = __builtin_amdgcn_exp2f(sv - mnew);
        l[h] = l[h] * alpha + wave_sum(p); o4[h] *= alpha; m[h] = mnew; pout[h] = p;
    }
    const int src0 = lane & 48;
#pragma unroll
    for (int i = 0; i < 16; ++i) {
#pragma unroll
        for (int h = 0; h < 4; ++h) o4[h] += vreg[i] * __shfl(pout[h], src0 + i);
    }
    __builtin_amdgcn_sched_barrier(0);
}
__device__ __forceinline__ void skey(const float* kb, const float* vb, const f32x4 (&q4)[4], float (&m)[4], float (&l)[4], f32x4 (&o4)[4], int lane) {
    const int li = lane & 15, gq = lane >> 4;
    const f32x4 kd = *(const f32x4*)(kb + 4 * li), vd = *(const f32x4*)(vb + 4 * li);
#pragma unroll
    for (int h = 0; h < 4; ++h) {
        float sv = (kd[0] * q4[h][0] + kd[1] * q4[h][1]) + (kd[2] * q4[h][2] + kd[3] * q4[h][3]);
        sv += __shfl_xor(sv, 1); sv += __shfl_xor(sv, 2); sv += __shfl_xor(sv, 4); sv += __shfl_xor(sv, 8);
        const float mnew = fmaxf(m[h], sv), alpha = __builtin_amdgcn_exp2f(m[h] - mnew), p = __builtin_amdgcn_exp2f(sv - mnew);
        l[h] = l[h] * alpha + p; o4[h] *= alpha; if (gq == 0) o4[h] += vd * p; m[h] = mnew;
    }
}

constexpr int S_ST = 0, S_MISC = 8 * 3 * 4 * 66 * 4;
__device__ __forceinline__ void sample_unit(const Params& P, LAS unsigned char* lds, int sb, int g, int tid, int lane, int wave) {
    const bf16_t* ACT = (const bf16_t*)(P.ws + WS_ACT); bf16_t* AB = (bf16_t*)(P.ws + WS_AB);
    LAS float* ST = (LAS float*)(lds + S_ST); LAS float* MISC = (LAS float*)(lds + S_MISC);
    const size_t row = (size_t)MP + sb;
    const int* ptab = (const int*)P.in[8] + sb * 16;
    const int li = lane & 15;
    __syncthreads();
    f32x4 q4[4];
#pragma unroll
    for (int h = 0; h < 4; ++h) { float t4[4]; unpack4(*(const u32x2*)(ACT + row * NIN + LQ + 64 * (4 * g + h) + 4 * li), t4); q4[h] = (f32x4){t4[0], t4[1], t4[2], t4[3]}; }
    float ms[4], ls[4]; f32x4 os[4];
#define S_RESET() do { _Pragma("unroll") for (int h = 0; h < 4; ++h) { ms[h] = MINIT; ls[h] = 0.f; os[h] = (f32x4){0.f, 0.f, 0.f, 0.f}; } } while (0)
#define S_PUBLISH(b2, doit) do { _Pragma("unroll") for (int h = 0; h < 4; ++h) { f32x4 v = os[h]; \
        _Pragma("unroll") for (int e = 0; e < 4; ++e) { float x = v[e]; x += __shfl_xor(x, 16); x += __shfl_xor(x, 32); v[e] = x; } \
        if (doit) { LAS float* st = ST + ((wave * 3 + (b2)) * 4 + h) * 66; if (lane < 16) *(LAS f32x4*)(st + 4 * lane) = v; if (lane == 0) { st[64] = ms[h]; st[65] = ls[h]; } } } } while (0)
    float pdummy[4], pc[4];
    S_RESET();
    { const size_t off = (((size_t)sb * 512 + 64 * wave) * 2 + g) * 64; stile(P.in[6] + off, P.in[7] + off, 128, (wave == 0) ? 1 : 0, q4, ms, ls, os, pdummy, lane); }
    if (wave == 0) { const size_t off = ((size_t)(sb * 512 + 511) * 2 + g) * 64; skey(P.out + O_SKW + off, P.out + O_SVW + off, q4, ms, ls, os, lane); }
    S_PUBLISH(1, true);
    S_RESET();
    stile((const float*)(P.ws + WS_KCS) + (size_t)(sb * 2 + g) * 4096, (const float*)(P.ws + WS_VCS) + (size_t)(sb * 2 + g) * 4096, 64, 0, q4, ms, ls, os, pc, lane);
    float imp = 0.f;
#pragma unroll
    for (int h = 0; h < 4; ++h) { const float pn = pc[h] / ls[h]; imp += pn + __shfl_down(pn, 16); }
    S_PUBLISH(2, wave == 0);
    const int jblk = 2 * li + (lane >> 5);
    const bool cand = ((lane >> 4) & 1) == 0 && jblk >= 1;
    unsigned key = cand ? ((__builtin_bit_cast(unsigned, imp) & 0xffffffe0u) | (unsigned)(31 - jblk)) : 0u;
    unsigned long long selpack = 0ull;
#pragma unroll
    for (int pick = 0; pick < 6; ++pick) {
        unsigned best = key;
#pragma unroll
        for (int o2 = 1; o2 < 64; o2 <<= 1) { const unsigned other = (unsigned)__shfl_xor((int)best, o2); best = other > best ? other : best; }
        const int bj = 31 - (int)(best & 31u);
        selpack |= (unsigned long long)bj << (5 * (pick + 1));
        if (cand && jblk == bj) key = 0u;
    }
    S_RESET();
    if (wave < 7) { const int blk = (int)((selpack >> (5 * wave)) & 31ull); const int page = __builtin_amdgcn_readfirstlane(ptab[blk >> 1]); const size_t off = (((size_t)page * 128 + (blk & 1) * 64) * 2 + g) * 64;
        stile(P.in[4] + off, P.in[5] + off, 128, 0, q4, ms, ls, os, pdummy, lane); }
    else skey(P.out + O_SKS + (size_t)sb * 128 + g * 64, P.out + O_SVS + (size_t)sb * 128 + g * 64, q4, ms, ls, os, lane);
    S_PUBLISH(0, true);
#undef S_RESET
#undef S_PUBLISH
    if (wave == 7) {
        const u32x4 raw = *(const u32x4*)(ACT + row * NIN + LVB + 8 * lane);
        float f[8]; f[0] = bf2f(raw.x); f[1] = bf2f(raw.x >> 16); f[2] = bf2f(raw.y); f[3] = bf2f(raw.y >> 16); f[4] = bf2f(raw.z); f[5] = bf2f(raw.z >> 16); f[6] = bf2f(raw.w); f[7] = bf2f(raw.w >> 16);
        float sm = 0.f;
#pragma unroll
        for (int i = 0; i < 8; ++i) sm += f[i];
        const float mean = wave_sum(sm) * (1.0f / 512.0f); float sq = 0.f;
#pragma unroll
        for (int i = 0; i < 8; ++i) { const float d = f[i] - mean; sq += d * d; }
        const float rstd = rsqrtf(wave_sum(sq) * (1.0f / 512.0f) + 1e-6f);
        if (lane == 0) { MISC[0] = mean; MISC[1] = rstd; }
    }
    __syncthreads();
    if (wave < 4) {
        const int h = wave, head = 4 * g + h;
        const LAS float* stc = ST + ((0 * 3 + 2) * 4 + h) * 66;
        float oa = bf2f(ACT[row * NIN + LNSA + 3 * head + 0]) * stc[lane] / stc[65];
#pragma unroll
        for (int b2 = 0; b2 < 2; ++b2) {
            float M = MINIT;
#pragma unroll
            for (int w = 0; w < 8; ++w) M = fmaxf(M, ST[((w * 3 + b2) * 4 + h) * 66 + 64]);
            float L = 0.f, O = 0.f;
#pragma unroll
            for (int w = 0; w < 8; ++w) { const LAS float* st = ST + ((w * 3 + b2) * 4 + h) * 66; const float f = __builtin_amdgcn_exp2f(st[64] - M); L += st[65] * f; O += st[lane] * f; }
            oa += bf2f(ACT[row * NIN + LNSA + 3 * head + 1 + b2]) * O / L;
        }
        const int col = 64 * head + lane;
        AB[row * DM + col] = (bf16_t)f2bf(oa * bf2f(ACT[row * NIN + LZA + col]));
    }
    if (tid < 256) {
        const int d = 256 * g + tid, gm = d >> 7;
        const float vn = (bf2f(ACT[row * NIN + LVB + d]) - MISC[0]) * MISC[1] * P.in[21][d] + P.in[22][d];
        P.out[O_SVCH + (size_t)sb * 512 + d] = vn;
        const float sv = P.in[23][(size_t)gm * 128 * 128] * vn + P.in[24][gm * 128];
        AB[row * DM + 512 + d] = (bf16_t)f2bf(bf2f(ACT[row * NIN + LU + d]) * sv * bf2f(ACT[row * NIN + LZB + d]));
    }
}

template <int MODE>
__device__ __forceinline__ void small_gemm(const Params& P, int c, int G, int wave, int lane) {
    const int lr = lane & 15, grp = lane >> 4;
    for (int t = c + G * wave; t < 512; t += G * 8) {
        const int rt = t & 7, ct = t >> 3;
        const size_t row = (size_t)MP + 16 * rt + lr;
        const bf16_t* A = (const bf16_t*)(P.ws + (MODE == 0 ? WS_AB : WS_H)) + row * DM + 8 * grp;
        const int wrow = (MODE == 0) ? (256 * (ct >> 4) + 128 * ((ct >> 1) & 1) + 32 * ((ct >> 2) & 3) + 16 * (ct & 1) + lr) : (16 * ct + lr);
        const bf16_t* W = (const bf16_t*)(P.ws + (MODE == 0 ? WS_WTBR : WS_WTOUT)) + (size_t)wrow * DM + 8 * grp;
        f32x4 acc0 = (f32x4){0.f, 0.f, 0.f, 0.f}, acc1 = (f32x4){0.f, 0.f, 0.f, 0.f};
#pragma unroll
        for (int ks = 0; ks < 16; ++ks) acc0 = __builtin_amdgcn_mfma_f32_16x16x32_bf16(*(const bf16x8*)(W + 32 * ks), *(const bf16x8*)(A + 32 * ks), acc0, 0, 0, 0);
#pragma unroll
        for (int ks = 16; ks < 32; ++ks) acc1 = __builtin_amdgcn_mfma_f32_16x16x32_bf16(*(const bf16x8*)(W + 32 * ks), *(const bf16x8*)(A + 32 * ks), acc1, 0, 0, 0);
        const int col = 16 * ct + 4 * grp;
        if (MODE == 0) {
            const int i = 16 * rt + lr, cc = col & 255;
            const size_t go = ((size_t)(((64 * 8 + (col >> 8)) * 8 + (i >> 6) * 4 + (cc >> 6)) * 32 + ((((i >> 4) & 3) * 2 + ((cc >> 5) & 1)) * 2 + ((cc >> 4) & 1))) * 64 + ((cc >> 2) & 3) * 16 + (i & 15)) * 4;
            const bf16_t* GB = (const bf16_t*)(P.ws + WS_GBUF);
            float sa[4], sb[4]; unpack4(*(const u32x2*)(GB + go), sa); unpack4(*(const u32x2*)(GB + go + (size_t)4 * 8 * 32 * 256), sb);
            u32x2 w; w.x = cvt_pk_bf16(sa[0] * acc0[0] + sb[0] * acc1[0], sa[1] * acc0[1] + sb[1] * acc1[1]); w.y = cvt_pk_bf16(sa[2] * acc0[2] + sb[2] * acc1[2], sa[3] * acc0[3] + sb[3] * acc1[3]);
            *(u32x2*)((bf16_t*)(P.ws + WS_H) + row * DM + col) = w;
        } else {
            const int sbi = 16 * rt + lr;
            const f32x4 xv = *(const f32x4*)(P.in[1] + (size_t)sbi * DM + col), gv = *(const f32x4*)((const float*)(P.ws + WS_MOD) + (size_t)(8 + sbi) * 3072 + 2048 + col);
            *(f32x4*)(P.out + O_YS + (size_t)sbi * DM + col) = xv + gv * (acc0 + acc1);
        }
    }
}

#define XB_TMO      128
#define XB_XCNT(j)  (256  + 64 * (j))
#define XB_XSUB(j)  (1280 + 64 * (j))
#define XB_XGEN(j)  (2304 + 64 * (j))
#define XB_TOP      3328
#define XB_TOPGEN   3392
#define XCD_BAR_WORDS 3456
#define XB_SPIN_CAP (1u << 18)
__device__ __forceinline__ unsigned xb_ld(unsigned* p)              { return __hip_atomic_load(p, __ATOMIC_RELAXED, __HIP_MEMORY_SCOPE_AGENT); }
__device__ __forceinline__ unsigned xb_add(unsigned* p, unsigned v) { return __hip_atomic_fetch_add(p, v, __ATOMIC_RELAXED, __HIP_MEMORY_SCOPE_AGENT); }
__device__ __forceinline__ unsigned xb_xcc_id() { return (unsigned)__builtin_amdgcn_s_getreg((3 << 11) | 20) & 0xFu; }
#define XB_SPIN(cond, bar) do { unsigned _sp = 0; while (cond) { __builtin_amdgcn_s_sleep(1); \
    if ((++_sp & 255u) == 0u) { if (xb_ld(&(bar)[XB_TMO])) break; if (_sp > XB_SPIN_CAP) { atomicAdd(&(bar)[XB_TMO], 1u); break; } } } } while (0)
struct XcdBarrier { unsigned* bar; unsigned x; volatile LAS unsigned* st; };
__device__ __forceinline__ XcdBarrier xcd_barrier_post(unsigned* bar, volatile LAS unsigned* st) {
    XcdBarrier b; b.bar = bar; b.x = xb_xcc_id(); b.st = st;
    if (threadIdx.x == 0) (void)xb_add(&bar[XB_XCNT(b.x)], 1u);
    return b;
}
__device__ __forceinline__ void xcd_barrier_complete(unsigned* bar, unsigned x, unsigned& nloc, unsigned& nx) {
    const unsigned G = gridDim.x * gridDim.y * gridDim.z;
    unsigned sum, cnt, mine, sp = 0u;
    for (;;) {
        sum = 0u; cnt = 0u; mine = 0u;
#pragma unroll
        for (unsigned j = 0; j < 16; ++j) { const unsigned c = xb_ld(&bar[XB_XCNT(j)]); sum += c; cnt += (c > 0u) ? 1u : 0u; mine = (j == x) ? c : mine; }
        if (sum == G) break;
        __builtin_amdgcn_s_sleep(1);
        if ((++sp & 255u) == 0u) { if (xb_ld(&bar[XB_TMO])) break; if (sp > XB_SPIN_CAP) { atomicAdd(&bar[XB_TMO], 1u); break; } }
    }
    nloc = mine > 0u ? mine : 1u; nx = cnt > 0u ? cnt : 1u;
}
__device__ __forceinline__ void xcd_barrier(const XcdBarrier& b) {
    asm volatile("s_waitcnt vmcnt(0)" ::: "memory");
    __syncthreads();
    if (threadIdx.x == 0) {
        unsigned* bar = b.bar;
        __builtin_amdgcn_s_waitcnt(0);
        unsigned nloc = b.st[0], nx = b.st[1];
        if (nloc == 0u) { xcd_barrier_complete(bar, b.x, nloc, nx); b.st[0] = nloc; b.st[1] = nx; }
        const unsigned old = xb_add(&bar[XB_XSUB(b.x)], 1u);
        const unsigned gen = old / nloc;
        if (old + 1u == (gen + 1u) * nloc) {
            __builtin_amdgcn_fence(__ATOMIC_RELEASE, "agent");
            asm volatile("s_waitcnt vmcnt(0)" ::: "memory");
            const unsigned og = xb_add(&bar[XB_TOP], 1u);
            const unsigned tg = og / nx;
            if (og + 1u == (tg + 1u) * nx) xb_add(&bar[XB_TOPGEN], 1u);
            else XB_SPIN(xb_ld(&bar[XB_TOPGEN]) == tg, bar);
            __builtin_amdgcn_fence(__ATOMIC_ACQUIRE, "agent");
            xb_add(&bar[XB_XGEN(b.x)], 1u);
            asm volatile("s_waitcnt vmcnt(0)" ::: "memory");
        } else {
            XB_SPIN(xb_ld(&bar[XB_XGEN(b.x)]) == gen, bar);
            __builtin_amdgcn_fence(__ATOMIC_ACQUIRE, "agent");
            asm volatile("s_waitcnt vmcnt(0)" ::: "memory");
        }
    }
    __syncthreads();
}

__global__ void __launch_bounds__(512, 2) mk_fwd(Params P) {
    extern __shared__ __attribute__((aligned(16))) unsigned char lds_raw[];
    LAS unsigned char* lds = (LAS unsigned char*)lds_raw;
    const int tid = threadIdx.x, lane = tid & 63, wave = __builtin_amdgcn_readfirstlane(tid >> 6);
    const int G = gridDim.x, c = blockIdx.x, gw = c * 8 + wave, NGW = G * 8, gtid = c * 512 + tid, NT = G * 512;
    cg::grid_group grid = cg::this_grid();
    const int lo = P.ph_lo, hi = P.ph_hi;
    if (tid < 16) ((LAS unsigned*)(lds + LDS_XB))[tid] = 0u;
    __syncthreads();
    const XcdBarrier bar = xcd_barrier_post((unsigned*)(P.ws + WS_CTL), (volatile LAS unsigned*)(lds + LDS_XB));
    if (hi < 0) grid.sync();
#define IN(k) (lo <= (k) && (k) < hi)
#define SEAM(k) do { if (IN(k) && IN((k) + 1)) xcd_barrier(bar); } while (0)
    unsigned char* ws = P.ws;
    if (IN(0)) for (int rep = 0; rep < MK_REP0; ++rep) { p0_prologue(P, lds, gw, NGW, lane, wave, gtid, NT); }
    SEAM(0);
    if (IN(1)) for (int rep = 0; rep < MK_REP1; ++rep) { p1_hrows(P, gw, NGW, lane); }
    SEAM(1);
    if (IN(2)) for (int rep = 0; rep < MK_REP2; ++rep) {
        pg8::Gemm gm{(const bf16_t*)(ws + WS_H), (const bf16_t*)(ws + WS_WTIN), DM, DM, DM};
        pg8::StaticOrder S; S.init(MPAD / 256, NIN / 256, G, c);
        EpiInProj E{(bf16_t*)(ws + WS_ACT), (bf16_t*)(ws + WS_VT), (bf16_t*)(ws + WS_GBUF), P.out, P.in[15], P.in[16], (const float*)(ws + WS_ROPE), lds + LDS_EPI};
        pg8::gemm_phase<EpiInProj, pg8::StaticOrder>(lds, gm, S, E);
        { const int nwg = (MPAD / 256) * (NIN / 256), nlast = nwg % G;
          if (nlast != 0 && c >= nlast) { const int nidle = (G - nlast) * 8, iw = (c - nlast) * 8 + wave;
              for (int u = (1616 + 776) + iw; u < 4096; u += nidle) pool_item(P, (LAS float*)(lds + wave * 16384), u, lane); }
          else if (nlast == 0) { for (int u = (1616 + 776) + gw; u < 4096; u += NGW) pool_item(P, (LAS float*)(lds + wave * 16384), u, lane); } }
    }
    SEAM(2);
    if (IN(3)) for (int rep = 0; rep < MK_REP3; ++rep) { p3_compress(P, lds, gw, NGW, lane, wave); }
    SEAM(3);
    if (IN(4)) for (int rep = 0; rep < MK_REP4; ++rep) {
        asm volatile("" ::: "memory");
        for (int i = 0;; ++i) { const int a = (i & 1) ? (i + 1) * G - 1 - c : i * G + c; if (a >= 512 || a < 0) break; attn_unit(P, lds, a & 7, 63 - (a >> 3), tid, lane, wave); }
        {
            unsigned* qctr = (unsigned*)(ws + WS_CTL) + 3584;
            LAS unsigned* qsl = (LAS unsigned*)(lds + LDS_XB + 32);
            for (;;) {
                __syncthreads();
                if (tid == 0) *qsl = __hip_atomic_fetch_add(qctr, 1u, __ATOMIC_RELAXED, __HIP_MEMORY_SCOPE_AGENT);
                __syncthreads();
                const int u = (int)*qsl;
                if (u >= 512) break;
                if (u < 256) gmlp_unit(P, lds, u >> 5, (u >> 1) & 15, u & 1, tid, lane, wave);
                else { const int su = u - 256; sample_unit(P, lds, su >> 1, su & 1, tid, lane, wave); }
            }
        }
        __syncthreads();
    }
    SEAM(4);
    if (IN(5)) for (int rep = 0; rep < MK_REP5; ++rep) {
        pg8::Gemm gm{(const bf16_t*)(ws + WS_AB), (const bf16_t*)(ws + WS_WTBR), DM, DM, 512};
        small_gemm<0>(P, c, G, wave, lane);
        pg8::PairOrder S; S.S.init(MP / 256, DM / 256, G, c);
        EpiMix E{(const bf16_t*)(ws + WS_GBUF), (bf16_t*)(ws + WS_H)};
        pg8::gemm_phase<EpiMix, pg8::PairOrder>(lds, gm, S, E);
    }
    SEAM(5);
    if (IN(6)) for (int rep = 0; rep < MK_REP6; ++rep) {
        pg8::Gemm gm{(const bf16_t*)(ws + WS_H), (const bf16_t*)(ws + WS_WTOUT), DM, DM, DM};
        small_gemm<1>(P, c, G, wave, lane);
        pg8::StaticOrder S; S.init(MP / 256, DM / 256, G, c);
        EpiOut E{P.in[0], P.in[1], (const float*)(ws + WS_MOD), P.out};
        pg8::gemm_phase<EpiOut, pg8::StaticOrder>(lds, gm, S, E);
    }
#undef IN
#undef SEAM
}

extern "C" void kernel_launch(void* const* d_in, const int* in_sizes, int n_in, void* d_out, int out_size, void* d_ws, size_t ws_size, hipStream_t stream) {
    static int grid = 0;
    if (grid == 0) {
        if (n_in != 28 || out_size != (int)O_END || ws_size < WS_END) { fprintf(stderr, "kernel_launch: unexpected shapes (n_in %d, out %d, ws %zu); nothing launched\n", n_in, out_size, ws_size); grid = -1; return; }
        int dev = 0, cus = 0, per_cu = 0;
        if (hipGetDevice(&dev) != hipSuccess || hipDeviceGetAttribute(&cus, hipDeviceAttributeMultiprocessorCount, dev) != hipSuccess) { grid = -1; return; }
        if (hipFuncSetAttribute((const void*)mk_fwd, hipFuncAttributeMaxDynamicSharedMemorySize, LDS_BYTES) != hipSuccess) { fprintf(stderr, "kernel_launch: hipFuncSetAttribute failed\n"); grid = -1; return; }
        if (hipOccupancyMaxActiveBlocksPerMultiprocessor(&per_cu, (const void*)mk_fwd, 512, LDS_BYTES) != hipSuccess || per_cu < 1) { fprintf(stderr, "kernel_launch: occupancy query failed (%d)\n", per_cu); (void)hipGetLastError(); per_cu = 1; }
        if (per_cu > 1) per_cu = 1;
        grid = cus * per_cu;
    }
    if (grid < 0) return;
    if (hipMemsetAsync((char*)d_ws + WS_CTL, 0, CTL_BYTES, stream) != hipSuccess) { fprintf(stderr, "kernel_launch: hipMemsetAsync failed\n"); return; }
    Params p{};
    for (int i = 0; i < 28; ++i) p.in[i] = (const float*)d_in[i];
    p.out = (float*)d_out; p.ws = (unsigned char*)d_ws;
#if MK_N_LAUNCHES == 1
    p.ph_lo = 0; p.ph_hi = 7;
    void* args[] = {&p};
    hipError_t e = hipLaunchCooperativeKernel((const void*)mk_fwd, dim3(grid), dim3(512), args, LDS_BYTES, stream);
    if (e != hipSuccess) fprintf(stderr, "kernel_launch: cooperative launch failed: %s (grid %d)\n", hipGetErrorString(e), grid);
#else
    for (int ph = 0; ph < 7; ++ph) {
        p.ph_lo = ph; p.ph_hi = ph + 1;
        void* args[] = {&p};
        hipError_t e = hipLaunchCooperativeKernel((const void*)mk_fwd, dim3(grid), dim3(512), args, LDS_BYTES, stream);
        if (e != hipSuccess) { fprintf(stderr, "kernel_launch: launch %d failed: %s (grid %d)\n", ph, hipGetErrorString(e), grid); break; }
    }
#endif
}
```

Measured before the change: 708.7 us.

## Fuse block compression into in-proj epilogue, use DPP reductions, rebalance prologue

Removes the separate compression phase and its grid barrier by computing compressed K/V block means and projections inside the input-projection GEMM epilogue. Cross-lane shuffles in wave reductions and decode scoring are replaced with DPP moves and readlane, and the decode P broadcast goes through LDS. The prologue adaLN GEMM is split finer with deeper prefetch, positional sums are hoisted out of pool items, the V transpose layout is permuted, and attention gains a static-bound fast path plus an overlapped window copy. Several unrelated changes raise register pressure and correctness risk.

```diff
diff --git a/kernel.hip b/kernel.hip
--- a/kernel.hip
+++ b/kernel.hip
@@ -29,6 +29,7 @@
 constexpr int LQ = 0, LK = 512, LV = 896, LZA = 1280, LU = 1792, LVB = 2304, LZB = 2816, LGA = 3328, LGB = 4352, LNSA = 5376;
 constexpr float C2Q = 0.125f * 1.4426950408889634f;
 constexpr float NEGBIG = -1e30f, MINIT = -1e29f;
+#define VPERM32(k) (8 * (((k) >> 2) & 3) + 4 * (((k) >> 4) & 1) + ((k) & 3))
 constexpr size_t O_YP = 0, O_YS = 16777216, O_PKC = 16908288, O_PVC = 19005440, O_PKS = 21102592, O_PVS = 23199744, O_PKW = 25296896, O_PVW = 25821184,
                  O_SKC = 26345472, O_SVC = 26361856, O_SKS = 26378240, O_SVS = 26394624, O_SKW = 26411008, O_SVW = 34799616, O_SVCH = 43188224, O_END = 43253760;
 constexpr size_t MiB = 1u << 20;
@@ -58,15 +59,31 @@
     if (r + 8 < nrows) *(u32x4*)(dst0 + (size_t)(r + 8) * pitch + ch * 8) = v1;
 }
 __device__ __forceinline__ float sigmoidf_(float x) { return __builtin_amdgcn_rcpf(1.0f + __builtin_amdgcn_exp2f(x * -1.4426950408889634f)); }
+template <int CTRL, int BANK_MASK>
+__device__ __forceinline__ float dpp_mov(float old, float x) { return __builtin_bit_cast(float, __builtin_amdgcn_update_dpp(__builtin_bit_cast(int, old), __builtin_bit_cast(int, x), CTRL, 0xF, BANK_MASK, false)); }
+template <int M>
+__device__ __forceinline__ float xs(float x) {
+    if (M == 1) return dpp_mov<0xB1, 0xF>(x, x);
+    if (M == 2) return dpp_mov<0x4E, 0xF>(x, x);
+    if (M == 8) return dpp_mov<0x128, 0xF>(x, x);
+    const float r = dpp_mov<0x104, 0x5>(x, x);
+    return dpp_mov<0x114, 0xA>(r, x);
+}
+__device__ __forceinline__ float rl(float x, int l) { return __builtin_bit_cast(float, __builtin_amdgcn_readlane(__builtin_bit_cast(int, x), l)); }
 __device__ __forceinline__ float wave_sum(float v) {
-#pragma unroll
-    for (int o = 1; o < 64; o <<= 1) v += __shfl_xor(v, o);
-    return v;
+    v += xs<1>(v); v += xs<2>(v); v += dpp_mov<0x124, 0xF>(v, v); v += xs<8>(v);
+    return (rl(v, 0) + rl(v, 16)) + (rl(v, 32) + rl(v, 48));
 }
 __device__ __forceinline__ float wave_max(float v) {
-#pragma unroll
-    for (int o = 1; o < 64; o <<= 1) v = fmaxf(v, __shfl_xor(v, o));
-    return v;
+    v = fmaxf(v, xs<1>(v)); v = fmaxf(v, xs<2>(v)); v = fmaxf(v, dpp_mov<0x124, 0xF>(v, v)); v = fmaxf(v, xs<8>(v));
+    return fmaxf(fmaxf(rl(v, 0), rl(v, 16)), fmaxf(rl(v, 32), rl(v, 48)));
+}
+__device__ __forceinline__ unsigned wave_max_u(unsigned u) {
+    auto mv = [](unsigned a, float moved) { const unsigned b = __builtin_bit_cast(unsigned, moved); return b > a ? b : a; };
+    float f = __builtin_bit_cast(float, u);
+    u = mv(u, xs<1>(f)); f = __builtin_bit_cast(float, u); u = mv(u, xs<2>(f)); f = __builtin_bit_cast(float, u); u = mv(u, dpp_mov<0x124, 0xF>(f, f)); f = __builtin_bit_cast(float, u); u = mv(u, xs<8>(f));
+    const unsigned a = (unsigned)__builtin_amdgcn_readlane((int)u, 0), b = (unsigned)__builtin_amdgcn_readlane((int)u, 16), c = (unsigned)__builtin_amdgcn_readlane((int)u, 32), d = (unsigned)__builtin_amdgcn_readlane((int)u, 48);
+    const unsigned ab = a > b ? a : b, cd = c > d ? c : d; return ab > cd ? ab : cd;
 }
 __device__ __forceinline__ float row0_bcast(float m) {
     const unsigned u = __builtin_bit_cast(unsigned, m);
@@ -188,9 +205,45 @@
 }
 }
 
+__device__ __forceinline__ float tred16(const float (&v)[16], int li) {
+    float w8[8], w4[4], w2[2];
+#pragma unroll
+    for (int t = 0; t < 8; ++t) { const float snd = (li & 8) ? v[t] : v[t + 8], kp = (li & 8) ? v[t + 8] : v[t]; w8[t] = kp + xs<8>(snd); }
+#pragma unroll
+    for (int t = 0; t < 4; ++t) { const float snd = (li & 4) ? w8[t] : w8[t + 4], kp = (li & 4) ? w8[t + 4] : w8[t]; w4[t] = kp + xs<4>(snd); }
+#pragma unroll
+    for (int t = 0; t < 2; ++t) { const float snd = (li & 2) ? w4[t] : w4[t + 2], kp = (li & 2) ? w4[t + 2] : w4[t]; w2[t] = kp + xs<2>(snd); }
+    const float snd = (li & 1) ? w2[0] : w2[1], kp = (li & 1) ? w2[1] : w2[0];
+    return kp + xs<1>(snd);
+}
+__device__ __forceinline__ void cmp_finish(const float (&red)[4], bf16_t* ACT, int which, int b, int kvh, int c0, LAS unsigned char* sw, int fr, int fq) {
+    typedef const float* cfp;
+    const __attribute__((address_space(4))) cfp* kin = (const __attribute__((address_space(4))) cfp*)__builtin_amdgcn_kernarg_segment_ptr();
+    const float* pe = kin[17 + which]; const float* w = kin[19 + which];
+    bf16_t* KC = (bf16_t*)((unsigned char*)ACT - WS_ACT + WS_KC); bf16_t* VCT = (bf16_t*)((unsigned char*)ACT - WS_ACT + WS_VCT);
+    const int d = 32 * (fr >> 3) + 16 * ((fr >> 2) & 1) + 4 * fq + (fr & 3), lane = fq * 16 + fr;
+    __builtin_amdgcn_sched_barrier(0);
+    float ps = 0.f;
+#pragma unroll 16
+    for (int r = 0; r < 32; ++r) ps += pe[r * 64 + d];
+    LAS f32x4* scr = (LAS f32x4*)sw;
+    scr[d] = (f32x4){(red[0] + ps) * (1.0f / 32.0f), (red[1] + ps) * (1.0f / 32.0f), (red[2] + ps) * (1.0f / 32.0f), (red[3] + ps) * (1.0f / 32.0f)};
+    asm volatile("s_waitcnt lgkmcnt(0)" ::: "memory");
+    float a[4] = {0.f, 0.f, 0.f, 0.f};
+#pragma unroll 32
+    for (int dd = 0; dd < 64; ++dd) { const float wv = w[dd * 64 + lane]; const f32x4 p = scr[dd]; a[0] += p[0] * wv; a[1] += p[1] * wv; a[2] += p[2] * wv; a[3] += p[3] * wv; }
+#pragma unroll
+    for (int i = 0; i < 4; ++i) {
+        const int c = c0 + 4 * (i >> 1) + (i & 1);
+        if (which == 0) KC[((size_t)(b * 64 + c) * 2 + kvh) * 64 + lane] = (bf16_t)f2bf(a[i]);
+        else VCT[((size_t)(b * 2 + kvh) * 64 + lane) * 64 + ((c & ~31) | VPERM32(c & 31))] = (bf16_t)f2bf(a[i]);
+    }
+    asm volatile("s_waitcnt lgkmcnt(0)" ::: "memory");
+}
 struct EpiInProj {
     bf16_t* ACT; bf16_t* VT; bf16_t* GB; float* out; const float* qng; const float* kng; const float* rope; LAS unsigned char* stg;
     __device__ __forceinline__ void operator()(f32x4 (&acc)[2][2][4][2], const pg8::Unit& u, int wr, int wc, int fr, int fq) const {
+        asm volatile("" : "+v"(fr), "+v"(fq));
         const int pn = u.pn;
         int type = 0, slot = 0;
         if (pn < 2) { type = 1; slot = 4 * pn + wc; }
@@ -205,6 +258,7 @@
 #pragma unroll
                 for (int n = 0; n < 2; ++n) g4[bj][n] = *(const f32x4*)(gn + 32 * bj + 16 * n + 4 * fq);
             const int br = slot >> 1, kvh = slot & 1;
+            const bool docmp = (type == 2) && br == 0 && u.pm < MP / 256;
 #pragma unroll
             for (int ai = 0; ai < 2; ++ai)
 #pragma unroll
@@ -251,8 +305,30 @@
                     }
                     { const int row0 = row - fr; stage_store_rows(stg + (wr * 4 + wc) * EPI_WAVE, fq * 16 + fr, fr, fq, wst, ACT + (size_t)row0 * NIN + ((type == 1) ? LQ : LK) + 64 * slot, NIN, MTOT - row0); }
                 }
+            if (docmp) {
+                int fqo = fq; asm volatile("" : "+v"(fqo));
+                float red[4];
+#pragma unroll
+                for (int ai = 0; ai < 2; ++ai)
+#pragma unroll
+                    for (int mp = 0; mp < 2; ++mp) {
+                        float cs[16];
+#pragma unroll
+                        for (int mm = 0; mm < 2; ++mm) {
+                            const float* p = out + (size_t)O_PKC + (size_t)(rbase + ai * 128 + (2 * mp + mm) * 16) * 128 + kvh * 64 + 4 * fqo;
+#pragma unroll
+                            for (int n = 0; n < 2; ++n) { const f32x4 a = *(const f32x4*)(p + 16 * n), b2 = *(const f32x4*)(p + 32 + 16 * n);
+#pragma unroll
+                                for (int j = 0; j < 4; ++j) { if (mm) { cs[4 * n + j] += a[j]; cs[8 + 4 * n + j] += b2[j]; } else { cs[4 * n + j] = a[j]; cs[8 + 4 * n + j] = b2[j]; } } }
+                        }
+                        red[ai * 2 + mp] = tred16(cs, fr);
+                        __builtin_amdgcn_sched_barrier(0);
+                    }
+                cmp_finish(red, ACT, 0, u.pm >> 3, kvh, (u.pm & 7) * 8 + 2 * wr, stg + (wr * 4 + wc) * EPI_WAVE, fr, fq);
+            }
         } else if (type == 3) {
             const int br = slot >> 1, kvh = slot & 1;
+            const bool docmp = br == 0 && u.pm < MP / 256;
 #pragma unroll
             for (int ai = 0; ai < 2; ++ai)
 #pragma unroll
@@ -265,7 +341,7 @@
                             if (br == 0) obase = (long)O_PVC + (long)row * 128 + kvh * 64;
                             else if (br == 1) obase = (long)O_PVS + (long)row * 128 + kvh * 64;
                             else if (t >= 1536) obase = (long)O_PVW + ((long)(b * 512 + t - 1536) * 2 + kvh) * 64;
-                            bf16_t* vt = VT + ((size_t)(b * 6 + slot) * 64) * SEQ + t;
+                            bf16_t* vt = VT + ((size_t)(b * 6 + slot) * 64) * SEQ + ((t & ~31) | VPERM32(t & 31));
 #pragma unroll
                             for (int bj = 0; bj < 2; ++bj)
 #pragma unroll
@@ -286,6 +362,23 @@
                         }
                     }
                 }
+            if (docmp) {
+                float red[4];
+#pragma unroll
+                for (int ai = 0; ai < 2; ++ai)
+#pragma unroll
+                    for (int mp = 0; mp < 2; ++mp) {
+                        float cs[16];
+#pragma unroll
+                        for (int bj = 0; bj < 2; ++bj)
+#pragma unroll
+                            for (int n = 0; n < 2; ++n)
+#pragma unroll
+                                for (int j = 0; j < 4; ++j) cs[8 * bj + 4 * n + j] = acc[ai][bj][2 * mp][n][j] + acc[ai][bj][2 * mp + 1][n][j];
+                        red[ai * 2 + mp] = tred16(cs, fr);
+                    }
+                cmp_finish(red, ACT, 1, u.pm >> 3, kvh, (u.pm & 7) * 8 + 2 * wr, stg + (wr * 4 + wc) * EPI_WAVE, fr, fq);
+            }
         } else if (pn >= 13 && pn <= 20) {
             bf16_t* gp = GB + ((size_t)((u.pm * 8 + (pn - 13)) * 8 + wr * 4 + wc) * 32) * 256 + (size_t)(fq * 16 + fr) * 4;
 #pragma unroll
@@ -408,17 +501,30 @@
     }
 }
 
-__device__ __forceinline__ void pool_item(const Params& P, LAS float* scr, int it, int lane_in) {
+__device__ __forceinline__ void pool_pe_sums(const Params& P, int lane, float (&pes)[2][2]) {
+    const int d0 = (2 * lane) & 63;
+#pragma unroll
+    for (int which = 0; which < 2; ++which) {
+        const float* pe = P.in[17 + which];
+        float p0 = 0.f, p1 = 0.f;
+#pragma unroll
+        for (int r = 0; r < 32; ++r) { const f32x2 v = *(const f32x2*)(pe + r * 64 + d0); p0 += v[0]; p1 += v[1]; }
+        pes[which][0] = p0; pes[which][1] = p1;
+    }
+}
+__device__ __forceinline__ void pool_item(const Params& P, LAS float* scr, int it, int lane_in, const float (&pes)[2][2]) {
     int lane = lane_in; asm volatile("" : "+v"(lane));
     unsigned char* ws = P.ws;
     const int sb = it >> 5, pg = (it >> 1) & 15, which = it & 1;
     const int page = ((const int*)P.in[8])[sb * 16 + pg];
     const float* src = P.in[2 + which] + (size_t)page * 128 * 128;
-    const float* pe = P.in[17 + which]; const float* w = P.in[19 + which];
+    const float* w = P.in[19 + which];
     const int d0 = (2 * lane) & 63;
-    float p0 = 0.f, p1 = 0.f;
-#pragma unroll 8
-    for (int r = 0; r < 32; ++r) { const f32x2 v = *(const f32x2*)(pe + r * 64 + d0); p0 += v[0]; p1 += v[1]; }
+    const float p0 = which ? pes[1][0] : pes[0][0], p1 = which ? pes[1][1] : pes[0][1];
+    float wv[64];
+#pragma unroll
+    for (int d = 0; d < 64; ++d) wv[d] = w[d * 64 + lane];
+    __builtin_amdgcn_sched_barrier(0);
 #pragma unroll
     for (int cb = 0; cb < 4; ++cb) {
         f32x2 v[32];
@@ -433,9 +539,17 @@
     float a[8];
 #pragma unroll
     for (int q = 0; q < 8; ++q) a[q] = 0.f;
-#pragma unroll 8
-    for (int d = 0; d < 64; ++d) { const float wv = w[d * 64 + lane]; const f32x4 pa = *(const LAS f32x4*)(scr + d * 8), pb = *(const LAS f32x4*)(scr + d * 8 + 4);
-        a[0] += pa[0] * wv; a[1] += pa[1] * wv; a[2] += pa[2] * wv; a[3] += pa[3] * wv; a[4] += pb[0] * wv; a[5] += pb[1] * wv; a[6] += pb[2] * wv; a[7] += pb[3] * wv; }
+#pragma unroll
+    for (int d8 = 0; d8 < 64; d8 += 8) {
+        f32x4 pa[8], pb[8];
+#pragma unroll
+        for (int e = 0; e < 8; ++e) { pa[e] = *(const LAS f32x4*)(scr + (d8 + e) * 8); pb[e] = *(const LAS f32x4*)(scr + (d8 + e) * 8 + 4); }
+        __builtin_amdgcn_sched_barrier(0);
+#pragma unroll
+        for (int e = 0; e < 8; ++e) { const float wd = wv[d8 + e];
+            a[0] += pa[e][0] * wd; a[1] += pa[e][1] * wd; a[2] += pa[e][2] * wd; a[3] += pa[e][3] * wd; a[4] += pb[e][0] * wd; a[5] += pb[e][1] * wd; a[6] += pb[e][2] * wd; a[7] += pb[e][3] * wd; }
+        __builtin_amdgcn_sched_barrier(0);
+    }
     float* dst = (float*)(ws + (which ? WS_VCS : WS_KCS));
 #pragma unroll
     for (int q = 0; q < 8; ++q) dst[((size_t)(sb * 2 + (q & 1)) * 64 + 4 * pg + (q >> 1)) * 64 + lane] = a[q];
@@ -446,55 +560,60 @@
 __device__ __forceinline__ void p0_prologue(const Params& P, LAS unsigned char* lds, int gw, int NGW, int lane_p, int wave, int gtid, int NT) {
     unsigned char* ws = P.ws;
     LAS float* scr = (LAS float*)(lds + wave * 16384);
-    constexpr int I_MOD = 9 * 48, I_WIN = 8 * 176, I_WBR = 8 * 32, I_WOUT = 8 * 32, I_POOL = NSB * 16 * 2;
+    constexpr int I_MOD = 9 * 96, I_WIN = 8 * 176, I_WBR = 8 * 32, I_WOUT = 8 * 32, I_POOL = NSB * 16 * 2;
     constexpr int POOL_P0 = 1616 + 776;
     constexpr int I_TOTAL = I_MOD + I_WIN + I_WBR + I_WOUT + I_POOL;
     constexpr int I_TR = I_WIN + I_WBR + I_WOUT;
     const bool modw = gw < I_MOD; const int io = gw - I_MOD;
-    static_assert(I_TR == 1920 && I_POOL == 4096 && I_MOD == 432 && POOL_P0 == 1616 + 776, "the deal below is written for these counts and a 2048-wave grid");
+    float pes[2][2] = {{0.f, 0.f}, {0.f, 0.f}};
+    if (!modw || NGW != 2048) pool_pe_sums(P, lane_p, pes);
+    static_assert(I_TR == 1920 && I_POOL == 4096 && I_MOD == 864 && POOL_P0 == 1616 + 776, "the deal below is written for these counts and a 2048-wave grid");
     for (int stp = 0;; ++stp) {
         int it;
         if (NGW != 2048) { it = gw + stp * NGW; if (it >= I_MOD + I_TR + POOL_P0) break; }
-        else if (modw) { if (stp == 0) it = gw; else break; }
+        else if (modw) { if (stp == 0) it = gw; else if (stp == 1) it = I_MOD + gw; else break; }
         else {
-            const int j = io - 776;
-            const int nT = (io < 776) ? 1 : (j < 304 ? 2 : 1), nP = (io < 776) ? 2 : 1;
+            const int nT = (io < 1056) ? 1 : 0, nP = (io >= 1056 && io < 1080) ? 3 : 2;
             if (stp >= nT + nP) break;
-            if (stp < nT) it = I_MOD + ((io < 776) ? io : (stp == 0 ? 776 + j : 1616 + j));
-            else it = I_MOD + I_TR + (stp - nT == 0 ? io : 1616 + io);
+            if (stp < nT) it = I_MOD + 864 + io;
+            else { const int pp = stp - nT; it = I_MOD + I_TR + (pp == 0 ? io : pp == 1 ? 1184 + io : 2368 + (io - 1056)); }
         }
         int lane = lane_p; asm volatile("" : "+v"(lane));
         if (it < I_MOD) {
-            const int mt = it / 48, ng = it % 48, lr = lane & 15, kq = lane >> 4;
+            const int mt = it / 96, ng = it % 96, lr = lane & 15, kq = lane >> 4;
             int arow_i = 16 * mt + lr; if (arow_i > 135) arow_i = 135;
             const float* arow = ((arow_i < 8) ? P.in[9] + (size_t)arow_i * DM : P.in[10] + (size_t)(arow_i - 8) * DM) + 4 * kq;
-            const float* bp = P.in[11] + (size_t)(4 * kq) * 3072 + 64 * ng + 4 * lr;
-            f32x4 macc[4];
-#pragma unroll
-            for (int nt = 0; nt < 4; ++nt) macc[nt] = (f32x4){0.f, 0.f, 0.f, 0.f};
-            f32x4 a0[4], b0[16], a1[4], b1[16];
+            const float* bp = P.in[11] + (size_t)(4 * kq) * 3072 + 32 * ng + 2 * lr;
+            f32x4 macc[2];
+#pragma unroll
+            for (int nt = 0; nt < 2; ++nt) macc[nt] = (f32x4){0.f, 0.f, 0.f, 0.f};
+            f32x4 a0[4], a1[4], a2[4]; f32x2 b0[16], b1[16], b2[16];
 #define MOD_LOAD(A_, B_, k0) do { _Pragma("unroll") for (int j = 0; j < 4; ++j) { A_[j] = *(const f32x4*)(arow + (k0) + 16 * j); \
-                _Pragma("unroll") for (int e = 0; e < 4; ++e) B_[4 * j + e] = *(const f32x4*)(bp + (size_t)((k0) + 16 * j + e) * 3072); } } while (0)
-#define MOD_MMA(A_, B_) do { _Pragma("unroll") for (int j = 0; j < 4; ++j) _Pragma("unroll") for (int e = 0; e < 4; ++e) _Pragma("unroll") for (int nt = 0; nt < 4; ++nt) \
+                _Pragma("unroll") for (int e = 0; e < 4; ++e) B_[4 * j + e] = *(const f32x2*)(bp + (size_t)((k0) + 16 * j + e) * 3072); } } while (0)
+#define MOD_MMA(A_, B_) do { _Pragma("unroll") for (int j = 0; j < 4; ++j) _Pragma("unroll") for (int e = 0; e < 4; ++e) _Pragma("unroll") for (int nt = 0; nt < 2; ++nt) \
                 macc[nt] = __builtin_amdgcn_mfma_f32_16x16x4f32(A_[j][e], B_[4 * j + e][nt], macc[nt], 0, 0, 0); } while (0)
-            MOD_LOAD(a0, b0, 0);
-            for (int k0 = 0; k0 < DM; k0 += 128) {
-                MOD_LOAD(a1, b1, k0 + 64);
+            MOD_LOAD(a0, b0, 0); MOD_LOAD(a1, b1, 64);
+            for (int k0 = 0; k0 < DM; k0 += 192) {
+                if (k0 + 128 < DM) MOD_LOAD(a2, b2, k0 + 128);
                 __builtin_amdgcn_sched_barrier(0);
                 MOD_MMA(a0, b0);
                 __builtin_amdgcn_sched_barrier(0);
-                if (k0 + 128 < DM) MOD_LOAD(a0, b0, k0 + 128);
+                if (k0 + 192 < DM) MOD_LOAD(a0, b0, k0 + 192);
                 __builtin_amdgcn_sched_barrier(0);
-                MOD_MMA(a1, b1);
+                if (k0 + 64 < DM) MOD_MMA(a1, b1);
+                __builtin_amdgcn_sched_barrier(0);
+                if (k0 + 256 < DM) MOD_LOAD(a1, b1, k0 + 256);
+                __builtin_amdgcn_sched_barrier(0);
+                if (k0 + 128 < DM) MOD_MMA(a2, b2);
                 __builtin_amdgcn_sched_barrier(0);
             }
 #undef MOD_LOAD
 #undef MOD_MMA
             float* MOD = (float*)(ws + WS_MOD);
-            const f32x4 bb = *(const f32x4*)(P.in[12] + 64 * ng + 4 * lr);
+            const f32x2 bb = *(const f32x2*)(P.in[12] + 32 * ng + 2 * lr);
 #pragma unroll
             for (int r = 0; r < 4; ++r) { const int row = 16 * mt + 4 * kq + r;
-                if (row < 136) *(f32x4*)(MOD + (size_t)row * 3072 + 64 * ng + 4 * lr) = (f32x4){macc[0][r] + bb[0], macc[1][r] + bb[1], macc[2][r] + bb[2], macc[3][r] + bb[3]}; }
+                if (row < 136) *(f32x2*)(MOD + (size_t)row * 3072 + 32 * ng + 2 * lr) = (f32x2){macc[0][r] + bb[0], macc[1][r] + bb[1]}; }
             continue;
         }
         it -= I_MOD;
@@ -522,7 +641,7 @@
             continue;
         }
         it -= I_WOUT;
-        pool_item(P, scr, it, lane);
+        pool_item(P, scr, it, lane, pes);
     }
     float* rope = (float*)(ws + WS_ROPE);
     for (int i = gtid; i < 2049 * 32; i += NT) {
@@ -536,73 +655,55 @@
     }
     bf16_t* tril = (bf16_t*)(ws + WS_TRIL);
     for (int i = gtid; i < 4 * 128 * 128; i += NT) { const int r = (i >> 7) & 127, cidx = i & 127; tril[i] = (cidx <= r) ? (bf16_t)f2bf(P.in[23][i]) : (bf16_t)0; }
-    for (int tk = blockIdx.x; tk < 2 * NSB * 2; tk += gridDim.x) {
-        const int w2 = tk >> 8, sb = (tk >> 1) & 127, half = tk & 1;
-        const f32x4* src = (const f32x4*)P.in[6 + w2] + (size_t)sb * 512 * 32 + 32 + half * 8176; f32x4* dst = (f32x4*)(P.out + (w2 ? O_SVW : O_SKW)) + (size_t)sb * 512 * 32 + half * 8176;
-        f32x4 cv[16];
-#pragma unroll
-        for (int u = 0; u < 16; ++u) { const int i = threadIdx.x + 512 * u; if (i < 8176) cv[u] = __builtin_nontemporal_load(src + i); }
-#pragma unroll
-        for (int u = 0; u < 16; ++u) { const int i = threadIdx.x + 512 * u; if (i < 8176) __builtin_nontemporal_store(cv[u], dst + i); }
-    }
-}
-
+}
+
+__device__ __forceinline__ void p1_row(const Params& P, int row, const f32x4 (&v)[4], int lane) {
+    const float* MOD = (const float*)(P.ws + WS_MOD); bf16_t* H = (bf16_t*)(P.ws + WS_H); const float* ng = P.in[13];
+    unsigned long long* o8 = (unsigned long long*)(H + (size_t)row * DM) + lane;
+    if (row >= MTOT) {
+#pragma unroll
+        for (int j = 0; j < 4; ++j) o8[64 * j] = 0ull;
+        return; }
+    const float* md = (row < MP) ? MOD + (size_t)(row >> 11) * 3072 : MOD + (size_t)(8 + row - MP) * 3072;
+    float s = 0.f;
+#pragma unroll
+    for (int j = 0; j < 4; ++j) s += (v[j][0] * v[j][0] + v[j][1] * v[j][1]) + (v[j][2] * v[j][2] + v[j][3] * v[j][3]);
+    const float rstd = rsqrtf(wave_sum(s) * (1.0f / DM) + 1e-6f);
+#pragma unroll
+    for (int j = 0; j < 4; ++j) {
+        const int col = 4 * lane + 256 * j;
+        const f32x4 g = *(const f32x4*)(ng + col), sh = *(const f32x4*)(md + col), sc = *(const f32x4*)(md + 1024 + col);
+        const f32x4 h = (v[j] * rstd) * g * (sc + 1.0f) + sh;
+        o8[64 * j] = (unsigned long long)pk2(h[0], h[1]) | ((unsigned long long)pk2(h[2], h[3]) << 32);
+    }
+}
 __device__ __forceinline__ void p1_hrows(const Params& P, int gw, int NGW, int lane) {
-    const float* MOD = (const float*)(P.ws + WS_MOD); bf16_t* H = (bf16_t*)(P.ws + WS_H); const float* ng = P.in[13];
-    for (int row0 = gw; row0 < MPAD; row0 += 4 * NGW) {
-        f32x4 v[4][4];
-#pragma unroll
-        for (int q = 0; q < 4; ++q) { const int row = row0 + q * NGW; const int rr = row < MTOT ? row : 0;
-            const float* xr = (rr < MP) ? P.in[0] + (size_t)rr * DM : P.in[1] + (size_t)(rr - MP) * DM;
-#pragma unroll
-            for (int j = 0; j < 4; ++j) v[q][j] = __builtin_nontemporal_load((const f32x4*)xr + lane + 64 * j); }
-#pragma unroll
-        for (int q = 0; q < 4; ++q) {
-            const int row = row0 + q * NGW;
-            if (row >= MPAD) break;
-            unsigned long long* o8 = (unsigned long long*)(H + (size_t)row * DM) + lane;
-            if (row >= MTOT) {
-#pragma unroll
-                for (int j = 0; j < 4; ++j) o8[64 * j] = 0ull;
-                continue; }
-            const float* md = (row < MP) ? MOD + (size_t)(row >> 11) * 3072 : MOD + (size_t)(8 + row - MP) * 3072;
-            float s = 0.f;
-#pragma unroll
-            for (int j = 0; j < 4; ++j) s += (v[q][j][0] * v[q][j][0] + v[q][j][1] * v[q][j][1]) + (v[q][j][2] * v[q][j][2] + v[q][j][3] * v[q][j][3]);
-            const float rstd = rsqrtf(wave_sum(s) * (1.0f / DM) + 1e-6f);
-#pragma unroll
-            for (int j = 0; j < 4; ++j) {
-                const int col = 4 * lane + 256 * j;
-                const f32x4 g = *(const f32x4*)(ng + col), sh = *(const f32x4*)(md + col), sc = *(const f32x4*)(md + 1024 + col);
-                const f32x4 h = (v[q][j] * rstd) * g * (sc + 1.0f) + sh;
-                o8[64 * j] = (unsigned long long)pk2(h[0], h[1]) | ((unsigned long long)pk2(h[2], h[3]) << 32);
-            }
-        }
-    }
-}
-
-__device__ __forceinline__ void p3_compress(const Params& P, LAS unsigned char* lds, int gw, int NGW, int lane, int wave) {
-    LAS float* scr = (LAS float*)(lds + wave * 1024);
-    for (int it = gw; it < NBATCH * 64 * 2 * 2; it += NGW) {
-        const int b = it >> 8, c = (it >> 2) & 63, kvh = (it >> 1) & 1, which = it & 1;
-        const float* src = P.out + (which ? O_PVC : O_PKC) + ((size_t)(b * SEQ + 32 * c) * 2 + kvh) * 64;
-        const float* pe = P.in[17 + which]; const float* w = P.in[19 + which];
-        float s = 0.f;
-#pragma unroll
-        for (int r = 0; r < 32; ++r) s += src[(size_t)r * 128 + lane] + pe[r * 64 + lane];
-        scr[lane] = s * (1.0f / 32.0f);
-        asm volatile("s_waitcnt lgkmcnt(0)" ::: "memory");
-        float a = 0.f;
-#pragma unroll 8
-        for (int d = 0; d < 64; ++d) a += scr[d] * w[d * 64 + lane];
-        if (which == 0) ((bf16_t*)(P.ws + WS_KC))[((size_t)(b * 64 + c) * 2 + kvh) * 64 + lane] = (bf16_t)f2bf(a);
-        else ((bf16_t*)(P.ws + WS_VCT))[((size_t)(b * 2 + kvh) * 64 + lane) * 64 + c] = (bf16_t)f2bf(a);
-        asm volatile("s_waitcnt lgkmcnt(0)" ::: "memory");
+    int trip = 0;
+    for (int row0 = gw; row0 < MP; row0 += 4 * NGW, ++trip) {
+        const int xrow = MP + (gw >> 3); const bool extra = (trip == 1) && (gw & 7) == 0 && xrow < MPAD && NGW == 2048;
+        f32x4 v[5][4];
+#pragma unroll
+        for (int q = 0; q < 4; ++q) { const int row = row0 + q * NGW; const int rr = row < MP ? row : 0;
+#pragma unroll
+            for (int j = 0; j < 4; ++j) v[q][j] = __builtin_nontemporal_load((const f32x4*)(P.in[0] + (size_t)rr * DM) + lane + 64 * j); }
+        if (extra) { const int rr = (xrow < MTOT) ? xrow - MP : 0;
+#pragma unroll
+          for (int j = 0; j < 4; ++j) v[4][j] = __builtin_nontemporal_load((const f32x4*)(P.in[1] + (size_t)rr * DM) + lane + 64 * j); }
+#pragma unroll
+        for (int q = 0; q < 4; ++q) { const int row = row0 + q * NGW; if (row < MP) p1_row(P, row, v[q], lane); }
+        if (extra) p1_row(P, xrow, v[4], lane);
+    }
+    if (NGW != 2048) for (int row = MP + gw; row < MPAD; row += NGW) {
+        f32x4 v[4]; const int rr = row < MTOT ? row : MP;
+#pragma unroll
+        for (int j = 0; j < 4; ++j) v[j] = __builtin_nontemporal_load((const f32x4*)(P.in[1] + (size_t)(rr - MP) * DM) + lane + 64 * j);
+        p1_row(P, row, v, lane);
     }
 }
 
 constexpr int A_TILE = 32768, A_IMP = 3 * A_TILE, A_IMPS = A_IMP + 8 * 32 * 33 * 4, A_SEL = A_IMPS + 2 * 32 * 33 * 4;
-static_assert(A_SEL + 256 <= LDS_XB, "attention LDS map");
+constexpr int A_CPY = 141312;
+static_assert(A_SEL + 256 <= A_CPY && A_CPY + 8192 <= LDS_XB, "attention LDS map");
 #define ATT_BAR() do { asm volatile("s_waitcnt lgkmcnt(0)" ::: "memory"); __builtin_amdgcn_s_barrier(); asm volatile("" ::: "memory"); } while (0)
 
 struct TileSrc { const bf16_t* kb; const bf16_t* v0; const bf16_t* v1; unsigned kpitch, vpitch; };
@@ -626,13 +727,13 @@
     }
 }
 
-constexpr float ATT_M0 = -30.f, ATT_THR = 12.f;
-template <int MODE>
+constexpr float ATT_M0 = -30.f, ATT_THR = 12.f, ATT_SBOUND = 40.f;
+template <int MODE, bool STAT>
 __device__ __forceinline__ void attn_tile(const LAS unsigned char* Kg, const LAS unsigned char* Vg, const bf16x8 (&qf)[2][2], f32x4 (&O)[4][2], float (&mrun)[2], float (&lrun)[2], f32x4 (&s)[2][4],
                                           int lane_in, int kbase, const int (&qpos)[2], const float (&cinit)[2], bool emask) {
     int lane = lane_in; asm volatile("" : "+v"(lane));
     const int lr = lane & 15, grp = lane >> 4, sw = lr & 7;
-    const float c0[2] = {cinit[0] - mrun[0], cinit[1] - mrun[1]};
+    const float c0[2] = {STAT ? cinit[0] : cinit[0] - mrun[0], STAT ? cinit[1] : cinit[1] - mrun[1]};
 #pragma unroll
     for (int kt = 0; kt < 4; ++kt) {
         const bf16x8 k0 = *(const LAS bf16x8*)(Kg + (16 * kt + lr) * 128 + ((grp ^ sw) << 4));
@@ -648,11 +749,7 @@
     for (int c2 = 0; c2 < 2; ++c2)
 #pragma unroll
         for (int dt = 0; dt < 4; ++dt) {
-            const LAS unsigned char* vr = Vg + (16 * dt + lr) * 128 + 8 * (grp & 1);
-            const u32x2 lo = *(const LAS u32x2*)(vr + (((4 * c2 + (grp >> 1)) ^ sw) << 4));
-            const u32x2 hi = *(const LAS u32x2*)(vr + (((4 * c2 + 2 + (grp >> 1)) ^ sw) << 4));
-            const u32x4 vv = {lo.x, lo.y, hi.x, hi.y};
-            vf[c2][dt] = __builtin_bit_cast(bf16x8, vv);
+            vf[c2][dt] = *(const LAS bf16x8*)(Vg + (16 * dt + lr) * 128 + (((4 * c2 + grp) ^ sw) << 4));
         }
     if (emask) {
 #pragma unroll
@@ -669,6 +766,7 @@
                     s[qt][kt][r] = valid ? s[qt][kt][r] : NEGBIG;
                 }
     }
+    if (!STAT) {
     float mx[2];
 #pragma unroll
     for (int qt = 0; qt < 2; ++qt) {
@@ -689,6 +787,7 @@
 #pragma unroll
             for (int kt = 0; kt < 4; ++kt) s[qt][kt] -= delta;
         }
+    }
     }
 #pragma unroll
     for (int qt = 0; qt < 2; ++qt) {
@@ -709,7 +808,15 @@
     }
 }
 
-__device__ __forceinline__ void attn_unit(const Params& P, LAS unsigned char* lds, int b, int qb32, int tid, int lane, int wave) {
+struct WinCopy { int tk, i, G; };
+__device__ __forceinline__ void wincopy_addr(const Params& P, const WinCopy& cs, int tid, const f32x4*& src, f32x4*& dst) {
+    const int w2 = cs.tk >> 8, sb = (cs.tk >> 1) & 127, half = cs.tk & 1;
+    int idx = cs.i + tid; idx = idx < 8176 ? idx : 8175;
+    src = (const f32x4*)P.in[6 + w2] + (size_t)sb * 512 * 32 + 32 + half * 8176 + idx; dst = (f32x4*)(P.out + (w2 ? O_SVW : O_SKW)) + (size_t)sb * 512 * 32 + half * 8176 + idx;
+}
+__device__ __forceinline__ void wincopy_next(WinCopy& cs) { cs.i += 512; if (cs.i >= 8176) { cs.i = 0; cs.tk += cs.G; } }
+template <bool STAT>
+__device__ __forceinline__ void attn_unit(const Params& P, LAS unsigned char* lds, int b, int qb32, int tid, int lane, int wave, WinCopy& cs) {
     asm volatile("" : "+v"(tid), "+v"(lane));
     const bf16_t* ACT = (const bf16_t*)(P.ws + WS_ACT); bf16_t* AB = (bf16_t*)(P.ws + WS_AB);
     const int lr = lane & 15, grp = lane >> 4, g = wave >> 2;
@@ -742,7 +849,7 @@
     ATT_BAR();
     { const TileSrc s2 = attn_tile_src(P, b, 2, n_slc, lo); attn_dma(lds + 2 * A_TILE, s2, wave, lane); }
     {
-        attn_tile<0>(lds + g * 8192, lds + 16384 + g * 8192, qf, O, mrun, lrun, s, lane, 0, qpos, czero, true);
+        attn_tile<0, false>(lds + g * 8192, lds + 16384 + g * 8192, qf, O, mrun, lrun, s, lane, 0, qpos, czero, true);
 #pragma unroll
         for (int qt = 0; qt < 2; ++qt) {
             float lt = lrun[qt]; lt += __shfl_xor(lt, 16); lt += __shfl_xor(lt, 32);
@@ -757,42 +864,62 @@
         for (int i = tid; i < 2 * 32 * 32; i += 512) { const int gg = i >> 10, q = (i >> 5) & 31, j = i & 31;
             IMPS[(gg * 32 + q) * 33 + j] = (IMP[((4 * gg + 0) * 32 + q) * 33 + j] + IMP[((4 * gg + 1) * 32 + q) * 33 + j]) + (IMP[((4 * gg + 2) * 32 + q) * 33 + j] + IMP[((4 * gg + 3) * 32 + q) * 33 + j]); }
         ATT_BAR();
-        if (tid < 64) {
-            const int gg = tid >> 5, q = tid & 31;
+        {
+            const int pr = tid >> 3, sub = tid & 7;
             unsigned mask = 1u | (1u << qblk);
             if (qblk - 1 <= 6) mask = (qblk >= 31) ? 0xffffffffu : ((2u << qblk) - 1u);
             else {
-                const LAS float* v = IMPS + (gg * 32 + q) * 33;
-                for (int pick = 0; pick < 6; ++pick) { float best = -1.f; int bi = 1;
-                    for (int j = 1; j < qblk; ++j) { const float x = v[j]; if (!((mask >> j) & 1u) && x > best) { best = x; bi = j; } }
-                    mask |= 1u << bi; }
+                const LAS float* v = IMPS + pr * 33;
+                float x[4];
+#pragma unroll
+                for (int jj = 0; jj < 4; ++jj) { const int j = sub + 8 * jj; x[jj] = (j >= 1 && j < qblk) ? v[j] : -1.f; }
+#pragma unroll
+                for (int pick = 0; pick < 6; ++pick) {
+                    float best = x[0]; int bi = sub;
+#pragma unroll
+                    for (int jj = 1; jj < 4; ++jj) if (x[jj] > best) { best = x[jj]; bi = sub + 8 * jj; }
+#pragma unroll
+                    for (int o = 1; o < 8; o <<= 1) { const float ob = __shfl_xor(best, o); const int oi = __shfl_xor(bi, o); if (ob > best || (ob == best && oi < bi)) { best = ob; bi = oi; } }
+                    mask |= 1u << bi;
+#pragma unroll
+                    for (int jj = 0; jj < 4; ++jj) if (sub + 8 * jj == bi) x[jj] = -1.f;
+                }
             }
-            SEL[gg * 32 + q] = mask;
+            if (sub == 0) SEL[pr] = mask;
         }
         asm volatile("s_waitcnt vmcnt(4)" ::: "memory");
         ATT_BAR();
         selm[0] = SEL[g * 32 + lr]; selm[1] = SEL[g * 32 + 16 + lr];
     }
     int cur = 1, nxt = 0;
-    for (int T = 1; T < NT; ++T) {
-        const bool more = T + 2 < NT;
-        if (more) { const TileSrc sn = attn_tile_src(P, b, T + 2, n_slc, lo); attn_dma(lds + nxt * A_TILE, sn, wave, lane); }
-        const LAS unsigned char* Kg = lds + cur * A_TILE + g * 8192; const LAS unsigned char* Vg = Kg + 16384;
-        if (T <= n_slc) {
-            const int jb = T - 1;
-            const float cin[2] = {((selm[0] >> jb) & 1u) ? 0.f : NEGBIG, ((selm[1] >> jb) & 1u) ? 0.f : NEGBIG};
-            attn_tile<1>(Kg, Vg, qf, O, mrun, lrun, s, lane, 64 * jb, qpos, cin, jb == qblk);
-            if (T == n_slc) ATT_FINISH(1);
-        } else {
-            const int jt = lo + (T - 1 - n_slc);
-            const bool em = (64 * jt + 63 > t0) || (64 * jt <= t0 + 31 - 512);
-            attn_tile<2>(Kg, Vg, qf, O, mrun, lrun, s, lane, 64 * jt, qpos, czero, em);
-            if (T == NT - 1) ATT_FINISH(2);
-        }
-        if (more) asm volatile("s_waitcnt vmcnt(4)" ::: "memory"); else asm volatile("s_waitcnt vmcnt(0)" ::: "memory");
-        ATT_BAR();
-        cur = (cur == 2) ? 0 : cur + 1; nxt = (nxt == 2) ? 0 : nxt + 1;
-    }
+#define ATT_STEP_HEAD() const bool more = T + 2 < NT; \
+        const bool cp = cs.tk < 512; f32x4* cpd = nullptr; \
+        if (cp) { const f32x4* cps; wincopy_addr(P, cs, tid, cps, cpd); __builtin_amdgcn_global_load_lds((const unsigned*)cps, (LAS unsigned*)(lds + A_CPY + wave * 1024), 16, 0, 0); }     \
+        { const TileSrc sn = attn_tile_src(P, b, more ? T + 2 : NT - 1, n_slc, lo); attn_dma(lds + nxt * A_TILE, sn, wave, lane); }     \
+        const LAS unsigned char* Kg = lds + cur * A_TILE + g * 8192; const LAS unsigned char* Vg = Kg + 16384
+#define ATT_STEP_TAIL() asm volatile("s_waitcnt vmcnt(4)" ::: "memory"); \
+        if (cp) { const f32x4 cpv = *(const LAS f32x4*)(lds + A_CPY + wave * 1024 + lane * 16); __builtin_nontemporal_store(cpv, cpd); wincopy_next(cs); }     \
+        ATT_BAR(); \
+        cur = (cur == 2) ? 0 : cur + 1; nxt = (nxt == 2) ? 0 : nxt + 1
+    for (int T = 1; T <= n_slc; ++T) {
+        ATT_STEP_HEAD();
+        const int jb = T - 1;
+        const float cin[2] = {((selm[0] >> jb) & 1u) ? 0.f : NEGBIG, ((selm[1] >> jb) & 1u) ? 0.f : NEGBIG};
+        attn_tile<1, STAT>(Kg, Vg, qf, O, mrun, lrun, s, lane, 64 * jb, qpos, cin, jb == qblk);
+        ATT_STEP_TAIL();
+    }
+    ATT_FINISH(1);
+    for (int T = n_slc + 1; T < NT; ++T) {
+        ATT_STEP_HEAD();
+        const int jt = lo + (T - 1 - n_slc);
+        const bool em = (64 * jt + 63 > t0) || (64 * jt <= t0 + 31 - 512);
+        attn_tile<2, STAT>(Kg, Vg, qf, O, mrun, lrun, s, lane, 64 * jt, qpos, czero, em);
+        ATT_STEP_TAIL();
+    }
+    ATT_FINISH(2);
+    asm volatile("s_waitcnt vmcnt(0)" ::: "memory");
+#undef ATT_STEP_HEAD
+#undef ATT_STEP_TAIL
 #undef ATT_FINISH
 #pragma unroll
     for (int qt = 0; qt < 2; ++qt) {
@@ -814,18 +941,23 @@
     LAS f32x2* ST = (LAS f32x2*)(lds + G_ST); LAS bf16_t* Vnt = (LAS bf16_t*)(lds + G_VNT);
     const size_t R0 = (size_t)b * SEQ + 128 * ch;
     __syncthreads();
+    u32x4 vraw[4][2];
     {
         u32x4 raw[16];
 #pragma unroll
         for (int i = 0; i < 16; ++i) raw[i] = *(const u32x4*)(ACT + (R0 + wave + 8 * i) * NIN + LVB + 8 * lane);
+#pragma unroll
+        for (int i = 0; i < 4; ++i) { const int idx = tid + 512 * i, j2 = idx & 63, chn = idx >> 6;
+#pragma unroll
+            for (int h2 = 0; h2 < 2; ++h2) vraw[i][h2] = *(const u32x4*)(ACT + (R0 + 2 * j2 + h2) * NIN + LVB + 256 * gp + 8 * chn); }
+        __builtin_amdgcn_sched_barrier(0);
 #pragma unroll
         for (int i = 0; i < 16; ++i) {
             float f[8]; f[0] = bf2f(raw[i].x); f[1] = bf2f(raw[i].x >> 16); f[2] = bf2f(raw[i].y); f[3] = bf2f(raw[i].y >> 16); f[4] = bf2f(raw[i].z); f[5] = bf2f(raw[i].z >> 16); f[6] = bf2f(raw[i].w); f[7] = bf2f(raw[i].w >> 16);
             float sm = 0.f, sq = 0.f;
 #pragma unroll
             for (int e = 0; e < 8; ++e) { sm += f[e]; sq += f[e] * f[e]; }
-#pragma unroll
-            for (int o = 1; o < 64; o <<= 1) { sm += __shfl_xor(sm, o); sq += __shfl_xor(sq, o); }
+            sm = wave_sum(sm); sq = wave_sum(sq);
             const float mean = sm * (1.0f / 512.0f), var = fmaxf(sq * (1.0f / 512.0f) - mean * mean, 0.f);
             if (lane == 0) ST[wave + 8 * i] = (f32x2){mean, rsqrtf(var + 1e-6f)};
         }
@@ -833,38 +965,47 @@
     __syncthreads();
     {
         const float* vg = P.in[21] + 256 * gp; const float* vb = P.in[22] + 256 * gp;
-        u32x4 raw[4][2];
-#pragma unroll
-        for (int i = 0; i < 4; ++i) { const int idx = tid + 512 * i, j2 = idx & 63, chn = idx >> 6;
-#pragma unroll
-            for (int h2 = 0; h2 < 2; ++h2) raw[i][h2] = *(const u32x4*)(ACT + (R0 + 2 * j2 + h2) * NIN + LVB + 256 * gp + 8 * chn); }
 #pragma unroll
         for (int i = 0; i < 4; ++i) {
             const int idx = tid + 512 * i, j2 = idx & 63, chn = idx >> 6;
             const f32x2 st0 = ST[2 * j2], st1 = ST[2 * j2 + 1];
-            const unsigned w0[4] = {raw[i][0].x, raw[i][0].y, raw[i][0].z, raw[i][0].w}, w1[4] = {raw[i][1].x, raw[i][1].y, raw[i][1].z, raw[i][1].w};
+            const f32x4 g0 = *(const f32x4*)(vg + 8 * chn), g1 = *(const f32x4*)(vg + 8 * chn + 4), b0 = *(const f32x4*)(vb + 8 * chn), b1 = *(const f32x4*)(vb + 8 * chn + 4);
+            const float gv[8] = {g0[0], g0[1], g0[2], g0[3], g1[0], g1[1], g1[2], g1[3]}, bv[8] = {b0[0], b0[1], b0[2], b0[3], b1[0], b1[1], b1[2], b1[3]};
+            const unsigned w0[4] = {vraw[i][0].x, vraw[i][0].y, vraw[i][0].z, vraw[i][0].w}, w1[4] = {vraw[i][1].x, vraw[i][1].y, vraw[i][1].z, vraw[i][1].w};
 #pragma unroll
             for (int e = 0; e < 8; ++e) { const int d = 8 * chn + e;
                 const float a = bf2f(w0[e >> 1] >> (16 * (e & 1))), b2 = bf2f(w1[e >> 1] >> (16 * (e & 1)));
-                *(LAS unsigned*)(Vnt + d * VPITCH + 2 * j2) = cvt_pk_bf16((a - st0[0]) * st0[1] * vg[d] + vb[d], (b2 - st1[0]) * st1[1] * vg[d] + vb[d]); }
+                *(LAS unsigned*)(Vnt + d * VPITCH + 2 * j2) = cvt_pk_bf16((a - st0[0]) * st0[1] * gv[e] + bv[e], (b2 - st1[0]) * st1[1] * gv[e] + bv[e]); }
         }
     }
     __syncthreads();
     const int lr = lane & 15, grp = lane >> 4, g = 2 * gp + (wave >> 2);
     const bf16_t* tril = (const bf16_t*)(P.ws + WS_TRIL) + (size_t)g * 128 * 128;
+    u32x2 upre[8][2], zpre[8][2];
+#pragma unroll
+    for (int it = 0; it < 8; ++it)
+#pragma unroll
+        for (int t2 = 0; t2 < 2; ++t2) { const size_t row = R0 + 16 * it + lr; const int d0 = 256 * gp + 32 * wave + 16 * t2 + 4 * grp;
+            upre[it][t2] = *(const u32x2*)(ACT + row * NIN + LU + d0); zpre[it][t2] = *(const u32x2*)(ACT + row * NIN + LZB + d0); }
+    __builtin_amdgcn_sched_barrier(0);
     f32x4 acc[2][8];
 #pragma unroll
     for (int t2 = 0; t2 < 2; ++t2)
 #pragma unroll
         for (int it = 0; it < 8; ++it) acc[t2][it] = (f32x4){0.f, 0.f, 0.f, 0.f};
+    bf16x8 bfr[4][8];
+#pragma unroll
+    for (int ks = 0; ks < 4; ++ks)
+#pragma unroll
+        for (int it = 0; it < 8; ++it) if ((it >> 1) >= ks) bfr[ks][it] = *(const bf16x8*)(tril + (size_t)(16 * it + lr) * 128 + 32 * ks + 8 * grp);
+    __builtin_amdgcn_sched_barrier(0);
 #pragma unroll
     for (int ks = 0; ks < 4; ++ks) {
         const bf16x8 af0 = *(const LAS bf16x8*)(Vnt + (32 * wave + lr) * VPITCH + 32 * ks + 8 * grp);
         const bf16x8 af1 = *(const LAS bf16x8*)(Vnt + (32 * wave + 16 + lr) * VPITCH + 32 * ks + 8 * grp);
 #pragma unroll
         for (int it = 0; it < 8; ++it) {
-            if ((it >> 1) >= ks) { const bf16x8 bfr = *(const bf16x8*)(tril + (size_t)(16 * it + lr) * 128 + 32 * ks + 8 * grp);
-                acc[0][it] = __builtin_amdgcn_mfma_f32_16x16x32_bf16(af0, bfr, acc[0][it], 0, 0, 0); acc[1][it] = __builtin_amdgcn_mfma_f32_16x16x32_bf16(af1, bfr, acc[1][it], 0, 0, 0); }
+            if ((it >> 1) >= ks) { acc[0][it] = __builtin_amdgcn_mfma_f32_16x16x32_bf16(af0, bfr[ks][it], acc[0][it], 0, 0, 0); acc[1][it] = __builtin_amdgcn_mfma_f32_16x16x32_bf16(af1, bfr[ks][it], acc[1][it], 0, 0, 0); }
         }
     }
     const float* bs = P.in[24] + 128 * g;
@@ -875,14 +1016,14 @@
 #pragma unroll
         for (int t2 = 0; t2 < 2; ++t2) {
             const int d0 = 256 * gp + 32 * wave + 16 * t2 + 4 * grp;
-            float uu[4], zb[4]; unpack4(*(const u32x2*)(ACT + row * NIN + LU + d0), uu); unpack4(*(const u32x2*)(ACT + row * NIN + LZB + d0), zb);
+            float uu[4], zb[4]; unpack4(upre[it][t2], uu); unpack4(zpre[it][t2], zb);
             u32x2 w; w.x = cvt_pk_bf16(uu[0] * (acc[t2][it][0] + bsi) * zb[0], uu[1] * (acc[t2][it][1] + bsi) * zb[1]); w.y = cvt_pk_bf16(uu[2] * (acc[t2][it][2] + bsi) * zb[2], uu[3] * (acc[t2][it][3] + bsi) * zb[3]);
             *(u32x2*)(AB + row * DM + 512 + d0) = w;
         }
     }
 }
 
-__device__ __forceinline__ void stile(const float* kb, const float* vb, int stride, int kmin, const f32x4 (&q4)[4], float (&m)[4], float (&l)[4], f32x4 (&o4)[4], float (&pout)[4], int lane_in) {
+__device__ __forceinline__ void stile(const float* kb, const float* vb, int stride, int kmin, const f32x4 (&q4)[4], float (&m)[4], float (&l)[4], f32x4 (&o4)[4], float (&pout)[4], int lane_in, LAS f32x4* pb) {
     int lane = lane_in; asm volatile("" : "+v"(lane));
     const int li = lane & 15, gq = lane >> 4;
     __builtin_amdgcn_sched_barrier(0);
@@ -895,17 +1036,10 @@
     float sc[4];
 #pragma unroll
     for (int h = 0; h < 4; ++h) {
-        float v[16], w8[8], w4[4], w2[2];
+        float v[16];
 #pragma unroll
         for (int i = 0; i < 16; ++i) v[i] = (kreg[i][0] * q4[h][0] + kreg[i][1] * q4[h][1]) + (kreg[i][2] * q4[h][2] + kreg[i][3] * q4[h][3]);
-#pragma unroll
-        for (int t = 0; t < 8; ++t) { const float snd = (li & 8) ? v[t] : v[t + 8], kp = (li & 8) ? v[t + 8] : v[t]; w8[t] = kp + __shfl_xor(snd, 8); }
-#pragma unroll
-        for (int t = 0; t < 4; ++t) { const float snd = (li & 4) ? w8[t] : w8[t + 4], kp = (li & 4) ? w8[t + 4] : w8[t]; w4[t] = kp + __shfl_xor(snd, 4); }
-#pragma unroll
-        for (int t = 0; t < 2; ++t) { const float snd = (li & 2) ? w4[t] : w4[t + 2], kp = (li & 2) ? w4[t + 2] : w4[t]; w2[t] = kp + __shfl_xor(snd, 2); }
-        { const float snd = (li & 1) ? w2[0] : w2[1], kp = (li & 1) ? w2[1] : w2[0]; sc[h] = kp + __shfl_xor(snd, 1); }
-        __builtin_amdgcn_sched_barrier(0);
+        sc[h] = tred16(v, li);
     }
     const bool valid = (4 * li + gq) >= kmin;
 #pragma unroll
@@ -915,12 +1049,15 @@
         const float alpha = __builtin_amdgcn_exp2f(m[h] - mnew), p = __builtin_amdgcn_exp2f(sv - mnew);
         l[h] = l[h] * alpha + wave_sum(p); o4[h] *= alpha; m[h] = mnew; pout[h] = p;
     }
-    const int src0 = lane & 48;
+    pb[4 * li + gq] = (f32x4){pout[0], pout[1], pout[2], pout[3]};
+    asm volatile("s_waitcnt lgkmcnt(0)" ::: "memory");
 #pragma unroll
     for (int i = 0; i < 16; ++i) {
-#pragma unroll
-        for (int h = 0; h < 4; ++h) o4[h] += vreg[i] * __shfl(pout[h], src0 + i);
-    }
+        const f32x4 pk = pb[4 * i + gq];
+#pragma unroll
+        for (int h = 0; h < 4; ++h) o4[h] += vreg[i] * pk[h];
+    }
+    asm volatile("s_waitcnt lgkmcnt(0)" ::: "memory");
     __builtin_amdgcn_sched_barrier(0);
 }
 __device__ __forceinline__ void skey(const float* kb, const float* vb, const f32x4 (&q4)[4], float (&m)[4], float (&l)[4], f32x4 (&o4)[4], int lane) {
@@ -929,13 +1066,15 @@
 #pragma unroll
     for (int h = 0; h < 4; ++h) {
         float sv = (kd[0] * q4[h][0] + kd[1] * q4[h][1]) + (kd[2] * q4[h][2] + kd[3] * q4[h][3]);
-        sv += __shfl_xor(sv, 1); sv += __shfl_xor(sv, 2); sv += __shfl_xor(sv, 4); sv += __shfl_xor(sv, 8);
+        sv += xs<1>(sv); sv += xs<2>(sv); sv += xs<4>(sv); sv += xs<8>(sv);
         const float mnew = fmaxf(m[h], sv), alpha = __builtin_amdgcn_exp2f(m[h] - mnew), p = __builtin_amdgcn_exp2f(sv - mnew);
         l[h] = l[h] * alpha + p; o4[h] *= alpha; if (gq == 0) o4[h] += vd * p; m[h] = mnew;
     }
 }
 
-constexpr int S_ST = 0, S_MISC = 8 * 3 * 4 * 66 * 4;
+constexpr int S_ST = 0, S_MISC = 8 * 3 * 4 * 66 * 4, S_PB = 26624;
+static_assert(S_MISC + 64 <= S_PB, "decode unit LDS");
+constexpr int S_ST_ = 0;
 __device__ __forceinline__ void sample_unit(const Params& P, LAS unsigned char* lds, int sb, int g, int tid, int lane, int wave) {
     const bf16_t* ACT = (const bf16_t*)(P.ws + WS_ACT); bf16_t* AB = (bf16_t*)(P.ws + WS_AB);
     LAS float* ST = (LAS float*)(lds + S_ST); LAS float* MISC = (LAS float*)(lds + S_MISC);
@@ -952,12 +1091,13 @@
         _Pragma("unroll") for (int e = 0; e < 4; ++e) { float x = v[e]; x += __shfl_xor(x, 16); x += __shfl_xor(x, 32); v[e] = x; } \
         if (doit) { LAS float* st = ST + ((wave * 3 + (b2)) * 4 + h) * 66; if (lane < 16) *(LAS f32x4*)(st + 4 * lane) = v; if (lane == 0) { st[64] = ms[h]; st[65] = ls[h]; } } } } while (0)
     float pdummy[4], pc[4];
+    LAS f32x4* pb = (LAS f32x4*)(lds + S_PB + wave * 1024);
     S_RESET();
-    { const size_t off = (((size_t)sb * 512 + 64 * wave) * 2 + g) * 64; stile(P.in[6] + off, P.in[7] + off, 128, (wave == 0) ? 1 : 0, q4, ms, ls, os, pdummy, lane); }
+    { const size_t off = (((size_t)sb * 512 + 64 * wave) * 2 + g) * 64; stile(P.in[6] + off, P.in[7] + off, 128, (wave == 0) ? 1 : 0, q4, ms, ls, os, pdummy, lane, pb); }
     if (wave == 0) { const size_t off = ((size_t)(sb * 512 + 511) * 2 + g) * 64; skey(P.out + O_SKW + off, P.out + O_SVW + off, q4, ms, ls, os, lane); }
     S_PUBLISH(1, true);
     S_RESET();
-    stile((const float*)(P.ws + WS_KCS) + (size_t)(sb * 2 + g) * 4096, (const float*)(P.ws + WS_VCS) + (size_t)(sb * 2 + g) * 4096, 64, 0, q4, ms, ls, os, pc, lane);
+    stile((const float*)(P.ws + WS_KCS) + (size_t)(sb * 2 + g) * 4096, (const float*)(P.ws + WS_VCS) + (size_t)(sb * 2 + g) * 4096, 64, 0, q4, ms, ls, os, pc, lane, pb);
     float imp = 0.f;
 #pragma unroll
     for (int h = 0; h < 4; ++h) { const float pn = pc[h] / ls[h]; imp += pn + __shfl_down(pn, 16); }
@@ -968,16 +1108,14 @@
     unsigned long long selpack = 0ull;
 #pragma unroll
     for (int pick = 0; pick < 6; ++pick) {
-        unsigned best = key;
-#pragma unroll
-        for (int o2 = 1; o2 < 64; o2 <<= 1) { const unsigned other = (unsigned)__shfl_xor((int)best, o2); best = other > best ? other : best; }
+        const unsigned best = wave_max_u(key);
         const int bj = 31 - (int)(best & 31u);
         selpack |= (unsigned long long)bj << (5 * (pick + 1));
         if (cand && jblk == bj) key = 0u;
     }
     S_RESET();
     if (wave < 7) { const int blk = (int)((selpack >> (5 * wave)) & 31ull); const int page = __builtin_amdgcn_readfirstlane(ptab[blk >> 1]); const size_t off = (((size_t)page * 128 + (blk & 1) * 64) * 2 + g) * 64;
-        stile(P.in[4] + off, P.in[5] + off, 128, 0, q4, ms, ls, os, pdummy, lane); }
+        stile(P.in[4] + off, P.in[5] + off, 128, 0, q4, ms, ls, os, pdummy, lane, pb); }
     else skey(P.out + O_SKS + (size_t)sb * 128 + g * 64, P.out + O_SVS + (size_t)sb * 128 + g * 64, q4, ms, ls, os, lane);
     S_PUBLISH(0, true);
 #undef S_RESET
@@ -1124,7 +1262,7 @@
     const XcdBarrier bar = xcd_barrier_post((unsigned*)(P.ws + WS_CTL), (volatile LAS unsigned*)(lds + LDS_XB));
     if (hi < 0) grid.sync();
 #define IN(k) (lo <= (k) && (k) < hi)
-#define SEAM(k) do { if (IN(k) && IN((k) + 1)) xcd_barrier(bar); } while (0)
+#define SEAM(k) do { if ((k) != 3 && IN(k) && IN((k) + 1)) xcd_barrier(bar); } while (0)
     unsigned char* ws = P.ws;
     if (IN(0)) for (int rep = 0; rep < MK_REP0; ++rep) { p0_prologue(P, lds, gw, NGW, lane, wave, gtid, NT); }
     SEAM(0);
@@ -1136,16 +1274,20 @@
         EpiInProj E{(bf16_t*)(ws + WS_ACT), (bf16_t*)(ws + WS_VT), (bf16_t*)(ws + WS_GBUF), P.out, P.in[15], P.in[16], (const float*)(ws + WS_ROPE), lds + LDS_EPI};
         pg8::gemm_phase<EpiInProj, pg8::StaticOrder>(lds, gm, S, E);
         { const int nwg = (MPAD / 256) * (NIN / 256), nlast = nwg % G;
-          if (nlast != 0 && c >= nlast) { const int nidle = (G - nlast) * 8, iw = (c - nlast) * 8 + wave;
-              for (int u = (1616 + 776) + iw; u < 4096; u += nidle) pool_item(P, (LAS float*)(lds + wave * 16384), u, lane); }
-          else if (nlast == 0) { for (int u = (1616 + 776) + gw; u < 4096; u += NGW) pool_item(P, (LAS float*)(lds + wave * 16384), u, lane); } }
+          if (nlast != 0 && c >= nlast) { const int nidle = (G - nlast) * 8, iw = (c - nlast) * 8 + wave; float pes[2][2]; pool_pe_sums(P, lane, pes);
+              for (int u = (1616 + 776) + iw; u < 4096; u += nidle) pool_item(P, (LAS float*)(lds + wave * 16384), u, lane, pes); }
+          else if (nlast == 0) { float pes[2][2]; pool_pe_sums(P, lane, pes); for (int u = (1616 + 776) + gw; u < 4096; u += NGW) pool_item(P, (LAS float*)(lds + wave * 16384), u, lane, pes); } }
     }
     SEAM(2);
-    if (IN(3)) for (int rep = 0; rep < MK_REP3; ++rep) { p3_compress(P, lds, gw, NGW, lane, wave); }
     SEAM(3);
     if (IN(4)) for (int rep = 0; rep < MK_REP4; ++rep) {
         asm volatile("" ::: "memory");
-        for (int i = 0;; ++i) { const int a = (i & 1) ? (i + 1) * G - 1 - c : i * G + c; if (a >= 512 || a < 0) break; attn_unit(P, lds, a & 7, 63 - (a >> 3), tid, lane, wave); }
+        bool stat;
+        { const float gq = fabsf(P.in[15][lane]), gk = fabsf(P.in[16][lane]); stat = 64.0f * C2Q * wave_max(gq) * wave_max(gk) <= ATT_SBOUND; }
+        WinCopy cs{c, 0, G};
+        for (int i = 0;; ++i) { const int a = (i & 1) ? (i + 1) * G - 1 - c : i * G + c; if (a >= 512 || a < 0) break;
+            if (stat) attn_unit<true>(P, lds, a & 7, 63 - (a >> 3), tid, lane, wave, cs); else attn_unit<false>(P, lds, a & 7, 63 - (a >> 3), tid, lane, wave, cs); }
+        while (cs.tk < 512) { const f32x4* cps; f32x4* cpd; wincopy_addr(P, cs, tid, cps, cpd); __builtin_nontemporal_store(__builtin_nontemporal_load(cps), cpd); wincopy_next(cs); }
         {
             unsigned* qctr = (unsigned*)(ws + WS_CTL) + 3584;
             LAS unsigned* qsl = (LAS unsigned*)(lds + LDS_XB + 32);
```

Measured after the change: 617.2 us. 12.9% less time.
